# Performance work log

Measured on AMD Instinct MI355X. Metric: run time of the kernel, lower is better.

## Reference

```python
"""One inference step of a hybrid diffusion / flow-matching backbone (4 interleaved layers).

Layer i uses token mixer (i mod 2):
  0 -> bidirectional Hyena (order 2) gated long convolution via FFT
  1 -> grouped-query attention (per-head RMS-normed q/k, 2-D axial rotary on latent tokens,
       swept in 128-query blocks)
Every layer is followed by a dense SwiGLU FFN. Pre-RMSNorm + adaLN (shift, scale, gate from
SiLU(c) via a per-layer linear map) on every sub-layer; plain residual adds; one final RMSNorm.
Context tokens are an un-noised prefix processed with the SAME weights, modulated by c_ctx,
reading only context tokens. Latent tokens attend to latent + all context keys in one softmax;
the Hyena mixer treats context and latent as two separate sequences.

Inputs:
  x_prompt (BATCH, SEQ, D_MODEL)          context tokens of new requests (group i)
  x_sample (DEC_BATCH, DEC_SEQ, D_MODEL)  noisy latent tokens (group ii), grid width GRID_W
  cache_k  (DEC_BATCH, N_ATTN_LAYERS, PAST_LEN, N_KV_HEADS, HEAD_DIM)  cached context keys (normed, no rotary)
  cache_v  (DEC_BATCH, N_ATTN_LAYERS, PAST_LEN, N_KV_HEADS, HEAD_DIM)  cached context values
  c        (DEC_BATCH, D_MODEL)           conditioning vector of latent requests
  c_ctx    (D_MODEL,)                     learned constant conditioning of context tokens
  + weights
Outputs (tuple):
  y_prompt (BATCH, SEQ, D_MODEL)
  y_sample (DEC_BATCH, DEC_SEQ, D_MODEL)
  new_k    (BATCH, N_ATTN_LAYERS, SEQ, N_KV_HEADS, HEAD_DIM)
  new_v    (BATCH, N_ATTN_LAYERS, SEQ, N_KV_HEADS, HEAD_DIM)
"""
import math
import jax, jax.numpy as jnp
from jax import lax

D_MODEL = 1024
BATCH = 16
SEQ = 256
DEPTH = 4
DEC_BATCH = 4
DEC_SEQ = 1024
PAST_LEN = 512

GRID_W = 64
N_MIXERS = 2
N_HYENA_LAYERS = (DEPTH + N_MIXERS - 1) // N_MIXERS
N_ATTN_LAYERS = DEPTH // N_MIXERS
HEAD_DIM = 128
N_HEADS = D_MODEL // HEAD_DIM
N_KV_HEADS = 2
GROUP = N_HEADS // N_KV_HEADS
QKV_DIM = (N_HEADS + 2 * N_KV_HEADS) * HEAD_DIM
Q_BLOCK = 128
ROPE_THETA = 10000.0
D_FF = ((8 * D_MODEL + 3 * 256 - 1) // (3 * 256)) * 256
N_BANDS = 16
FILTER_EMB = 1 + 2 * N_BANDS
FILTER_HIDDEN = 64
DECAY_TARGET = 1e-2
FAST_DECAY_PCT = 0.3
SLOW_DECAY_PCT = 1.5
MIN_DECAY = math.log(DECAY_TARGET) / SLOW_DECAY_PCT
MAX_DECAY = math.log(DECAY_TARGET) / FAST_DECAY_PCT
EPS = 1e-6


def rmsnorm(x, g):
    x32 = x.astype(jnp.float32)
    y = x32 * lax.rsqrt(jnp.mean(x32 * x32, axis=-1, keepdims=True) + EPS)
    return (y * g.astype(jnp.float32)).astype(x.dtype)


def adaln(cond, w, b):
    m = jax.nn.silu(cond) @ w + b
    return jnp.split(m[..., None, :], 6, axis=-1)


def modulate(x, g, shift, scale):
    return rmsnorm(x, g) * (1.0 + scale) + shift


def short_conv3(z, w, b):
    zp = jnp.pad(z, ((0, 0), (1, 1), (0, 0)))
    return zp[:, :-2] * w[0] + zp[:, 1:-1] * w[1] + zp[:, 2:] * w[2] + b


def hyena_filters(L, w1, b1, freq, w2, b2, w3):
    f32 = jnp.float32
    t = jnp.arange(L, dtype=f32) / L
    bands = jnp.arange(1, N_BANDS + 1, dtype=f32)
    ang = 2.0 * math.pi * t[:, None] * bands[None, :]
    feats = jnp.concatenate([t[:, None], jnp.cos(ang), jnp.sin(ang)], axis=-1)
    freq = freq.astype(f32)
    h = jnp.sin(freq[0] * (feats @ w1.astype(f32) + b1.astype(f32)))
    h = jnp.sin(freq[1] * (h @ w2.astype(f32) + b2.astype(f32)))
    h = h @ w3.astype(f32)
    deltas = jnp.abs(jnp.linspace(MIN_DECAY, MAX_DECAY, D_MODEL, dtype=f32))
    window = jnp.exp(-t[:, None] * deltas[None, :])
    h_f = h[:, :D_MODEL] * window
    h_b = h[:, D_MODEL:] * window * (jnp.arange(L) > 0).astype(f32)[:, None]
    norm = jnp.sqrt(jnp.sum(h_f * h_f + h_b * h_b, axis=0, keepdims=True) + EPS)
    return h_f / norm, h_b / norm


def bidir_long_conv(u, h_f, h_b, bias):
    L = u.shape[1]
    n = 2 * L
    u32 = u.astype(jnp.float32)
    Hf = jnp.fft.rfft(h_f, n=n, axis=0)
    Hb = jnp.fft.rfft(h_b, n=n, axis=0)
    y_f = jnp.fft.irfft(jnp.fft.rfft(u32, n=n, axis=1) * Hf, n=n, axis=1)[:, :L]
    y_b = jnp.flip(jnp.fft.irfft(jnp.fft.rfft(jnp.flip(u32, axis=1), n=n, axis=1) * Hb, n=n, axis=1)[:, :L], axis=1)
    return (y_f + y_b + u32 * bias.astype(jnp.float32)).astype(u.dtype)


def hyena_mixer(h, w_in, conv_w, conv_b, f_w1, f_b1, f_freq, f_w2, f_b2, f_w3, bias, w_out):
    L = h.shape[1]
    z = short_conv3(h @ w_in, conv_w, conv_b)
    x0, x1, v = jnp.split(z, 3, axis=-1)
    h_f, h_b = hyena_filters(L, f_w1, f_b1, f_freq, f_w2, f_b2, f_w3)
    y = x0 * bidir_long_conv(x1 * v, h_f, h_b, bias)
    return y @ w_out


def qkv_heads(h, w_qkv, q_g, k_g):
    B, T, _ = h.shape
    qkv = h @ w_qkv
    q = qkv[..., :N_HEADS * HEAD_DIM].reshape(B, T, N_HEADS, HEAD_DIM)
    k = qkv[..., N_HEADS * HEAD_DIM:(N_HEADS + N_KV_HEADS) * HEAD_DIM].reshape(B, T, N_KV_HEADS, HEAD_DIM)
    v = qkv[..., (N_HEADS + N_KV_HEADS) * HEAD_DIM:].reshape(B, T, N_KV_HEADS, HEAD_DIM)
    return rmsnorm(q, q_g), rmsnorm(k, k_g), v


def axial_rope_tables(T):
    ROWS = T // GRID_W
    row = jnp.repeat(jnp.arange(ROWS), GRID_W).astype(jnp.float32)
    col = jnp.tile(jnp.arange(GRID_W), ROWS).astype(jnp.float32)
    half = HEAD_DIM // 2
    freqs = ROPE_THETA ** (-jnp.arange(0, half, 2, dtype=jnp.float32) / half)
    ang = jnp.concatenate([row[:, None] * freqs[None, :], col[:, None] * freqs[None, :]], axis=-1)
    return jnp.cos(ang), jnp.sin(ang)


def apply_rope(x, cos, sin):
    B, T, H, Dh = x.shape
    xr = x.astype(jnp.float32).reshape(B, T, H, Dh // 2, 2)
    a, b = xr[..., 0], xr[..., 1]
    c = cos[None, :, None, :]
    s = sin[None, :, None, :]
    out = jnp.stack([a * c - b * s, a * s + b * c], axis=-1)
    return out.reshape(B, T, H, Dh).astype(x.dtype)


def block_attention(q, k, v):
    B, Tq, _, _ = q.shape
    nblk = Tq // Q_BLOCK
    scale = HEAD_DIM ** -0.5
    qb = q.reshape(B, nblk, Q_BLOCK, N_KV_HEADS, GROUP, HEAD_DIM).swapaxes(0, 1)
    k32 = k.astype(jnp.float32)

    def one_block(qblk):
        s = jnp.einsum('bqkgd,bskd->bkgqs', qblk.astype(jnp.float32), k32) * scale
        p = jax.nn.softmax(s, axis=-1)
        return jnp.einsum('bkgqs,bskd->bqkgd', p.astype(v.dtype), v)

    o = lax.map(one_block, qb)
    return o.swapaxes(0, 1).reshape(B, Tq, N_HEADS * HEAD_DIM)


def swiglu(h, wg, wu, wd):
    return (jax.nn.silu(h @ wg) * (h @ wu)) @ wd


def setup_inputs(seed: int = 0) -> dict:
    key = jax.random.key(seed)
    ks = jax.random.split(key, 32)
    f32 = jnp.float32

    def nrm(k, shape, s):
        return jax.random.normal(k, shape, f32) * s

    D = D_MODEL
    NH, NA = N_HYENA_LAYERS, N_ATTN_LAYERS
    return {
        "x_prompt": nrm(ks[0], (BATCH, SEQ, D), 1.0),
        "x_sample": nrm(ks[1], (DEC_BATCH, DEC_SEQ, D), 1.0),
        "cache_k": nrm(ks[2], (DEC_BATCH, NA, PAST_LEN, N_KV_HEADS, HEAD_DIM), 1.0),
        "cache_v": nrm(ks[3], (DEC_BATCH, NA, PAST_LEN, N_KV_HEADS, HEAD_DIM), 1.0),
        "c": nrm(ks[4], (DEC_BATCH, D), 1.0),
        "c_ctx": nrm(ks[5], (D,), 1.0),
        "mod_w": nrm(ks[6], (DEPTH, D, 6 * D), 0.5 * D ** -0.5),
        "mod_b": nrm(ks[7], (DEPTH, 6 * D), 0.02),
        "norm_mix": 1.0 + nrm(ks[8], (DEPTH, D), 0.02),
        "norm_ffn": 1.0 + nrm(ks[9], (DEPTH, D), 0.02),
        "hy_w_in": nrm(ks[10], (NH, D, 3 * D), D ** -0.5),
        "hy_conv_w": nrm(ks[11], (NH, 3, 3 * D), 3 ** -0.5),
        "hy_conv_b": nrm(ks[12], (NH, 3 * D), 0.02),
        "hy_f_w1": nrm(ks[13], (NH, FILTER_EMB, FILTER_HIDDEN), FILTER_EMB ** -0.5),
        "hy_f_b1": nrm(ks[14], (NH, FILTER_HIDDEN), 0.02),
        "hy_f_freq": 1.0 + nrm(ks[15], (NH, 2, FILTER_HIDDEN), 0.02),
        "hy_f_w2": nrm(ks[16], (NH, FILTER_HIDDEN, FILTER_HIDDEN), FILTER_HIDDEN ** -0.5),
        "hy_f_b2": nrm(ks[17], (NH, FILTER_HIDDEN), 0.02),
        "hy_f_w3": nrm(ks[18], (NH, FILTER_HIDDEN, 2 * D), FILTER_HIDDEN ** -0.5),
        "hy_bias": nrm(ks[19], (NH, D), 0.1),
        "hy_w_out": nrm(ks[20], (NH, D, D), D ** -0.5),
        "at_w_qkv": nrm(ks[21], (NA, D, QKV_DIM), D ** -0.5),
        "at_q_norm": 1.0 + nrm(ks[22], (NA, HEAD_DIM), 0.02),
        "at_k_norm": 1.0 + nrm(ks[23], (NA, HEAD_DIM), 0.02),
        "at_w_out": nrm(ks[24], (NA, N_HEADS * HEAD_DIM, D), (N_HEADS * HEAD_DIM) ** -0.5),
        "ffn_w_gate": nrm(ks[25], (DEPTH, D, D_FF), D ** -0.5),
        "ffn_w_up": nrm(ks[26], (DEPTH, D, D_FF), D ** -0.5),
        "ffn_w_down": nrm(ks[27], (DEPTH, D_FF, D), D_FF ** -0.5),
        "final_norm": 1.0 + nrm(ks[28], (D,), 0.02),
    }


def reference(x_prompt, x_sample, cache_k, cache_v, c, c_ctx,
              mod_w, mod_b, norm_mix, norm_ffn,
              hy_w_in, hy_conv_w, hy_conv_b, hy_f_w1, hy_f_b1, hy_f_freq, hy_f_w2, hy_f_b2, hy_f_w3,
              hy_bias, hy_w_out,
              at_w_qkv, at_q_norm, at_k_norm, at_w_out,
              ffn_w_gate, ffn_w_up, ffn_w_down, final_norm):
    y_p = x_prompt
    y_s = x_sample
    cos_s, sin_s = axial_rope_tables(y_s.shape[1])
    new_k_list, new_v_list = [], []

    for i in range(DEPTH):
        sh_p, sc_p, g_p, sh2_p, sc2_p, g2_p = adaln(c_ctx, mod_w[i], mod_b[i])
        sh_s, sc_s, g_s, sh2_s, sc2_s, g2_s = adaln(c, mod_w[i], mod_b[i])
        h_p = modulate(y_p, norm_mix[i], sh_p, sc_p)
        h_s = modulate(y_s, norm_mix[i], sh_s, sc_s)
        j = i // N_MIXERS
        if i % N_MIXERS == 0:
            hy = (hy_w_in[j], hy_conv_w[j], hy_conv_b[j], hy_f_w1[j], hy_f_b1[j], hy_f_freq[j],
                  hy_f_w2[j], hy_f_b2[j], hy_f_w3[j], hy_bias[j], hy_w_out[j])
            m_p = hyena_mixer(h_p, *hy)
            m_s = hyena_mixer(h_s, *hy)
        else:
            q_p, k_p, v_p = qkv_heads(h_p, at_w_qkv[j], at_q_norm[j], at_k_norm[j])
            new_k_list.append(k_p)
            new_v_list.append(v_p)
            m_p = block_attention(q_p, k_p, v_p) @ at_w_out[j]
            q_s, k_s, v_s = qkv_heads(h_s, at_w_qkv[j], at_q_norm[j], at_k_norm[j])
            q_s = apply_rope(q_s, cos_s, sin_s)
            k_s = apply_rope(k_s, cos_s, sin_s)
            k_all = jnp.concatenate([k_s, cache_k[:, j]], axis=1)
            v_all = jnp.concatenate([v_s, cache_v[:, j]], axis=1)
            m_s = block_attention(q_s, k_all, v_all) @ at_w_out[j]
        y_p = y_p + g_p * m_p
        y_s = y_s + g_s * m_s
        f_p = modulate(y_p, norm_ffn[i], sh2_p, sc2_p)
        f_s = modulate(y_s, norm_ffn[i], sh2_s, sc2_s)
        y_p = y_p + g2_p * swiglu(f_p, ffn_w_gate[i], ffn_w_up[i], ffn_w_down[i])
        y_s = y_s + g2_s * swiglu(f_s, ffn_w_gate[i], ffn_w_up[i], ffn_w_down[i])

    y_prompt = rmsnorm(y_p, final_norm)
    y_sample = rmsnorm(y_s, final_norm)
    new_k = jnp.stack(new_k_list, axis=1)
    new_v = jnp.stack(new_v_list, axis=1)
    return (y_prompt, y_sample, new_k, new_v)
```

## Files before the change

kernel.hip:

```cpp
#include <hip/hip_runtime.h>
#include <hip/hip_cooperative_groups.h>
#include <cstdio>
#include <cstdint>
namespace cg = cooperative_groups;

typedef unsigned short bf16_t;
typedef short bf16x8 __attribute__((ext_vector_type(8)));
typedef float f32x4 __attribute__((ext_vector_type(4)));
typedef unsigned u32x4 __attribute__((ext_vector_type(4)));
typedef float f32x16 __attribute__((ext_vector_type(16)));

constexpr int D = 1024, MTOK = 8192, NPR = 4096;
constexpr int DFF = 2816, QKVD = 1536;
constexpr float EPS = 1e-6f;
constexpr float MIN_DECAY = -3.0701134573253944f, MAX_DECAY = -15.350567286626972f;

constexpr size_t MiB = 1u << 20;
constexpr size_t WS_MOD = 1 * MiB, WS_MODP = 2 * MiB, WS_FSQP = 6 * MiB, WS_RNORM = 7 * MiB, WS_FILT = 8 * MiB;
constexpr size_t WS_WIN = 28 * MiB, WS_WHO = 40 * MiB, WS_WQKV = 44 * MiB, WS_WAO = 50 * MiB, WS_WGU = 54 * MiB, WS_WDN = 98 * MiB;
constexpr size_t WS_Y = 120 * MiB, WS_XN = 152 * MiB, WS_R = 168 * MiB;
constexpr size_t WS_ZT = WS_R, WS_YG = WS_R + 48 * MiB, WS_P1 = WS_R + 64 * MiB;
constexpr size_t P1_HALF = (size_t)MTOK * D;
constexpr size_t WS_QKV = WS_R, WS_Q = WS_R + 24 * MiB, WS_KP = WS_R + 40 * MiB, WS_VP = WS_R + 42 * MiB, WS_O = WS_R + 44 * MiB;
constexpr size_t WS_H = WS_R;
constexpr size_t WS_KS = WS_R + 96 * MiB, WS_VS = WS_R + 102 * MiB, WS_FRG = WS_R + 108 * MiB, WS_END = WS_R + 130 * MiB;
constexpr size_t FRG_J = 11 * MiB / 2, FRG_L1 = (size_t)1024 * (4 * 256 + 40);
constexpr size_t FILT_J = 10 * MiB / 4;
constexpr size_t FILT_L1 = 1024 * 512;

constexpr int LDS_BYTES = 147456;

struct Params {
  const float* in[29];
  float* out;
  unsigned char* ws;
  int ph_lo, ph_hi;
};
typedef const __attribute__((address_space(4))) Params* KP;
enum { I_XP = 0, I_XS, I_CK, I_CV, I_C, I_CCTX, I_MODW, I_MODB, I_NMIX, I_NFFN, I_HWIN, I_HCW, I_HCB, I_FW1, I_FB1, I_FFREQ, I_FW2, I_FB2, I_FW3,
       I_HBIAS, I_HWOUT, I_WQKV, I_QN, I_KN, I_WAO, I_WG, I_WU, I_WD, I_FN };

__device__ __forceinline__ bf16_t f2bf(float f) { unsigned u = __float_as_uint(f); u += 0x7FFFu + ((u >> 16) & 1u); return (bf16_t)(u >> 16); }
__device__ __forceinline__ float bf2f(bf16_t b) { return __uint_as_float(((unsigned)b) << 16); }
__device__ __forceinline__ unsigned pack2(float lo, float hi) { return (unsigned)f2bf(lo) | ((unsigned)f2bf(hi) << 16); }
__device__ __forceinline__ float wave_sum(float v) {
#pragma unroll
  for (int o = 32; o >= 1; o >>= 1) v += __shfl_xor(v, o);
  return v;
}
__device__ __forceinline__ float wave_max(float v) {
#pragma unroll
  for (int o = 32; o >= 1; o >>= 1) v = fmaxf(v, __shfl_xor(v, o));
  return v;
}
__device__ __forceinline__ int tidx() { int t = threadIdx.x; asm volatile("" : "+v"(t)); return t; }
__device__ __forceinline__ int cond_of(int m) { return m < NPR ? 4 : ((m - NPR) >> 10); }
__device__ __forceinline__ float silu_f(float x) { return x / (1.f + expf(-x)); }
__device__ __forceinline__ float sin_rev(float r) { return __builtin_amdgcn_sinf(r - rintf(r)); }
__device__ __forceinline__ float cos_rev(float r) { return __builtin_amdgcn_cosf(r - rintf(r)); }
constexpr float INV_2PI = 0.15915494309189535f;

struct TileDesc { const float* src; bf16_t* dst; int K, N, k0, n0, mode; };
constexpr int H_WIN = 16 * 24, H_WHO = 16 * 8, H_WQKV = 16 * 12, H_WAO = 16 * 8, H_G = 2 * 16 * 22, H_DN = 2 * 44 * 8;
constexpr int NT_CVT_HALF = H_WIN + H_WHO + H_WQKV + H_WAO + 2 * H_G + H_DN;
__device__ __forceinline__ TileDesc cvt_decode(KP p, int t, int late) {
  TileDesc d;
  if (t < H_WIN) { const int l = late, r = t; d.src = p->in[I_HWIN] + (size_t)l * D * 3072; d.dst = (bf16_t*)(p->ws + WS_WIN) + (size_t)l * 3072 * D; d.K = D; d.N = 3072; d.k0 = (r / 24) * 64; d.n0 = (r % 24) * 128; d.mode = 0; return d; }
  t -= H_WIN;
  if (t < H_WHO) { const int l = late, r = t; d.src = p->in[I_HWOUT] + (size_t)l * D * D; d.dst = (bf16_t*)(p->ws + WS_WHO) + (size_t)l * D * D; d.K = D; d.N = D; d.k0 = (r / 8) * 64; d.n0 = (r % 8) * 128; d.mode = 0; return d; }
  t -= H_WHO;
  if (t < H_WQKV) { const int l = late, r = t; d.src = p->in[I_WQKV] + (size_t)l * D * QKVD; d.dst = (bf16_t*)(p->ws + WS_WQKV) + (size_t)l * QKVD * D; d.K = D; d.N = QKVD; d.k0 = (r / 12) * 64; d.n0 = (r % 12) * 128; d.mode = 0; return d; }
  t -= H_WQKV;
  if (t < H_WAO) { const int l = late, r = t; d.src = p->in[I_WAO] + (size_t)l * D * D; d.dst = (bf16_t*)(p->ws + WS_WAO) + (size_t)l * D * D; d.K = D; d.N = D; d.k0 = (r / 8) * 64; d.n0 = (r % 8) * 128; d.mode = 0; return d; }
  t -= H_WAO;
  if (t < 2 * H_G) { const int up = t >= H_G ? 1 : 0; t -= up * H_G; const int l = 2 * late + t / (16 * 22), r = t % (16 * 22);
    d.src = p->in[up ? I_WU : I_WG] + (size_t)l * D * DFF; d.dst = (bf16_t*)(p->ws + WS_WGU) + (size_t)l * 2 * DFF * D; d.K = D; d.N = DFF; d.k0 = (r / 22) * 64; d.n0 = (r % 22) * 128; d.mode = 1 + up; return d; }
  t -= 2 * H_G;
  { const int l = 2 * late + t / (44 * 8), r = t % (44 * 8); d.src = p->in[I_WD] + (size_t)l * DFF * D; d.dst = (bf16_t*)(p->ws + WS_WDN) + (size_t)l * D * DFF; d.K = DFF; d.N = D; d.k0 = (r / 8) * 64; d.n0 = (r % 8) * 128; d.mode = 0; return d; }
}
__device__ __forceinline__ void cvt_load(const TileDesc& d, int tid, f32x4 (&v)[4]) {
  const int r = tid >> 5, c4 = (tid & 31) * 4;
#pragma unroll
  for (int h = 0; h < 4; ++h) v[h] = *(const f32x4*)(d.src + (size_t)(d.k0 + r + 16 * h) * d.N + d.n0 + c4);
}
__device__ __forceinline__ void cvt_to_lds(float* tile, int tid, const f32x4 (&v)[4]) {
  const int r = tid >> 5, c4 = (tid & 31) * 4;
#pragma unroll
  for (int h = 0; h < 4; ++h) { float* q = tile + (r + 16 * h) * 129 + c4; q[0] = v[h][0]; q[1] = v[h][1]; q[2] = v[h][2]; q[3] = v[h][3]; }
}
__device__ __forceinline__ void cvt_store(const TileDesc& cur, const float* tile, int tid) {
  const int n = tid >> 2, kc = (tid & 3) * 16;
  u32x4 w0, w1;
  w0.x = pack2(tile[(kc + 0) * 129 + n], tile[(kc + 1) * 129 + n]); w0.y = pack2(tile[(kc + 2) * 129 + n], tile[(kc + 3) * 129 + n]);
  w0.z = pack2(tile[(kc + 4) * 129 + n], tile[(kc + 5) * 129 + n]); w0.w = pack2(tile[(kc + 6) * 129 + n], tile[(kc + 7) * 129 + n]);
  w1.x = pack2(tile[(kc + 8) * 129 + n], tile[(kc + 9) * 129 + n]); w1.y = pack2(tile[(kc + 10) * 129 + n], tile[(kc + 11) * 129 + n]);
  w1.z = pack2(tile[(kc + 12) * 129 + n], tile[(kc + 13) * 129 + n]); w1.w = pack2(tile[(kc + 14) * 129 + n], tile[(kc + 15) * 129 + n]);
  const int ng = cur.n0 + n;
  const int row = cur.mode == 0 ? ng : ((ng >> 7) * 256 + (ng & 127) + (cur.mode == 2 ? 128 : 0));
  bf16_t* o = cur.dst + (size_t)row * cur.K + cur.k0 + kc;
  *(u32x4*)o = w0; *(u32x4*)(o + 8) = w1;
}
__device__ void cvt_all(KP p, float* lds_f, int late, int start, int count, int stride) {
  const int tid = tidx();
  float* tileA = lds_f; float* tileB = lds_f + 64 * 129 + 64;
  if (count <= 0) return;
  TileDesc d0 = cvt_decode(p, start, late), d1 = d0;
  f32x4 va[4], vb[4];
  cvt_load(d0, tid, va);
  if (count > 1) { d1 = cvt_decode(p, start + stride, late); cvt_load(d1, tid, vb); }
  __syncthreads();
  for (int i = 0;; i += 2) {
    cvt_to_lds(tileA, tid, va);
    const TileDesc ca = d0;
    const bool hasA = i + 2 < count;
    if (hasA) { d0 = cvt_decode(p, start + (i + 2) * stride, late); cvt_load(d0, tid, va); }
    __syncthreads();
    cvt_store(ca, tileA, tid);
    if (i + 1 >= count) break;
    cvt_to_lds(tileB, tid, vb);
    const TileDesc cb = d1;
    const bool hasB = i + 3 < count;
    if (hasB) { d1 = cvt_decode(p, start + (i + 3) * stride, late); cvt_load(d1, tid, vb); }
    __syncthreads();
    cvt_store(cb, tileB, tid);
    if (!hasA) break;
  }
  __syncthreads();
}

constexpr int NT_MOD = 4 * 3 * 16;
__device__ void task_mod(KP p, int t, float* sl  , float* modp) {
  const int tid = tidx();
  const int l = t / 48, rem = t % 48, cb = rem / 16, kc = rem % 16;
  __syncthreads();
  if (tid < 320) {
    const int j = tid >> 6, k = kc * 64 + (tid & 63);
    const float x = j < 4 ? p->in[I_C][j * D + k] : p->in[I_CCTX][k];
    sl[tid] = silu_f(x);
  }
  __syncthreads();
  const int n = cb * 2048 + tid * 4;
  const float* w = p->in[I_MODW] + ((size_t)l * D + kc * 64) * 6144 + n;
  f32x4 a0 = {0.f, 0.f, 0.f, 0.f}, a1 = a0, a2 = a0, a3 = a0, a4 = a0;
#pragma unroll 8
  for (int k = 0; k < 64; ++k) {
    const f32x4 wv = *(const f32x4*)(w + (size_t)k * 6144);
    a0 += wv * sl[k]; a1 += wv * sl[64 + k]; a2 += wv * sl[128 + k]; a3 += wv * sl[192 + k]; a4 += wv * sl[256 + k];
  }
  float* o = modp + ((size_t)(kc * 4 + l) * 5) * 6144 + n;
  *(f32x4*)o = a0; *(f32x4*)(o + 6144) = a1; *(f32x4*)(o + 2 * 6144) = a2; *(f32x4*)(o + 3 * 6144) = a3; *(f32x4*)(o + 4 * 6144) = a4;
}

constexpr int NT_FILT = 320;
constexpr int FL_H1 = 0, FL_H2 = 4160, FL_W1 = 8320, FL_W2 = FL_W1 + 2112, FL_W3 = FL_W2 + 4096, FL_END = FL_W3 + 16384;
__device__ void task_filt(KP p, int t, float* fl) {
  const int tid = tidx(), lane = tid & 63, wid = __builtin_amdgcn_readfirstlane(tid >> 6);
  const int combo = t >> 3, nchunk = t & 7;
  const int j = combo / 20, r = combo % 20;
  const int lsel = r < 4 ? 0 : 1, tchunk = r < 4 ? r : r - 4, L = lsel ? 1024 : 256;
  const int tt = lane, tpos = tchunk * 64 + tt;
  const float tn = (float)tpos / (float)L;
  float* h1 = fl + FL_H1; float* h2 = fl + FL_H2; float* w1 = fl + FL_W1; float* w2 = fl + FL_W2; float* w3 = fl + FL_W3;
  const float* b1 = p->in[I_FB1] + j * 64; const float* fr = p->in[I_FFREQ] + j * 128; const float* b2 = p->in[I_FB2] + j * 64;
  __syncthreads();
  {
    const f32x4* g1 = (const f32x4*)(p->in[I_FW1] + (size_t)j * 33 * 64); const f32x4* g2 = (const f32x4*)(p->in[I_FW2] + (size_t)j * 64 * 64);
    const float* g3 = p->in[I_FW3] + (size_t)j * 64 * 2048 + nchunk * 256;
    for (int i = tid; i < 528; i += 512) ((f32x4*)w1)[i] = g1[i];
    for (int i = tid; i < 1024; i += 512) ((f32x4*)w2)[i] = g2[i];
#pragma unroll
    for (int h = 0; h < 8; ++h) { const int i = tid + 512 * h, v = i >> 6, c4 = (i & 63) * 4; *(f32x4*)(w3 + v * 256 + c4) = *(const f32x4*)(g3 + (size_t)v * 2048 + c4); }
  }
  __syncthreads();
  const int u0 = wid * 8;
  {
    float acc[8];
#pragma unroll
    for (int uu = 0; uu < 8; ++uu) acc[uu] = tn * w1[u0 + uu];
#pragma unroll 4
    for (int b = 1; b <= 16; ++b) {
      const float rev = tn * (float)b;
      const float cs = cos_rev(rev), sn = sin_rev(rev);
#pragma unroll
      for (int uu = 0; uu < 8; ++uu) acc[uu] += cs * w1[b * 64 + u0 + uu] + sn * w1[(16 + b) * 64 + u0 + uu];
    }
#pragma unroll
    for (int uu = 0; uu < 8; ++uu) h1[tt * 65 + u0 + uu] = sin_rev(INV_2PI * (fr[u0 + uu] * (acc[uu] + b1[u0 + uu])));
  }
  __syncthreads();
  {
    float acc[8];
#pragma unroll
    for (int uu = 0; uu < 8; ++uu) acc[uu] = 0.f;
#pragma unroll 8
    for (int v = 0; v < 64; ++v) {
      const float hv = h1[tt * 65 + v];
#pragma unroll
      for (int uu = 0; uu < 8; ++uu) acc[uu] += hv * w2[v * 64 + u0 + uu];
    }
#pragma unroll
    for (int uu = 0; uu < 8; ++uu) h2[tt * 65 + u0 + uu] = sin_rev(INV_2PI * (fr[64 + u0 + uu] * (acc[uu] + b2[u0 + uu])));
  }
  __syncthreads();
  float* fsq = (float*)(p->ws + WS_FSQP) + ((size_t)((j * 2 + lsel) * 16 + tchunk)) * 2048;
  const int nb = nchunk * 256 + wid * 32;
  float acc[32];
#pragma unroll
  for (int q = 0; q < 32; ++q) acc[q] = 0.f;
#pragma unroll 4
  for (int v = 0; v < 64; ++v) {
    const float hv = h2[tt * 65 + v];
    const float* wr = w3 + v * 256 + wid * 32;
#pragma unroll
    for (int q = 0; q < 32; ++q) acc[q] += hv * wr[q];
  }
#pragma unroll
  for (int q = 0; q < 32; ++q) {
    const int n = nb + q, c = n & 1023; const bool isb = n >= 1024;
    const float delta = fabsf(MIN_DECAY + (MAX_DECAY - MIN_DECAY) * ((float)c / 1023.f));
    float val = acc[q] * __expf(-tn * delta);
    if (isb && tpos == 0) val = 0.f;
    bf16_t* rec = (bf16_t*)(p->ws + WS_FRG) + (size_t)j * FRG_J + (lsel ? FRG_L1 : 0) + (size_t)c * (4 * L + 40);
    if (isb && tpos == 0) rec[0] = 0;
    else { const int i = isb ? (L + tpos) : (L - tpos); const bf16_t bv = f2bf(val); rec[i] = bv; rec[2 * L + 40 + i - 1] = bv; }
    acc[q] = val * val;
  }
  __syncthreads();
#pragma unroll
  for (int q = 0; q < 32; ++q) h1[(wid * 32 + q) * 65 + lane] = acc[q];
  __syncthreads();
  if (tid < 256) { float s = 0.f; for (int k = 0; k < 64; ++k) s += h1[tid * 65 + ((k + tid) & 63)]; fsq[nchunk * 256 + tid] = s; }
}

__device__ void phase_p0(KP p, unsigned char* lds) {
  float* fl = (float*)lds;
  const int G = gridDim.x, b = blockIdx.x, tid = tidx();
  for (int t = b; t < NT_FILT + NT_MOD / 2; t += G) {
    __syncthreads();
    if (t < NT_FILT) task_filt(p, t, fl);
    else task_mod(p, t - NT_FILT, fl, (float*)(p->ws + WS_ZT));
  }
  cvt_all(p, fl, 0, b, (NT_CVT_HALF - b + G - 1) / G, G);
  {
    bf16_t* KS = (bf16_t*)(p->ws + WS_KS); bf16_t* VS = (bf16_t*)(p->ws + WS_VS);
    const int n = 4 * 2 * 512 * 256;
    for (int i = b * 512 + tid; i < n; i += G * 512) {
      const int e = i & 255, pos = (i >> 8) & 511, j = (i >> 17) & 1, bb = i >> 18;
      const size_t o = ((size_t)(j * 4 + bb) * 1536 + 1024 + pos) * 256 + e;
      KS[o] = f2bf(p->in[I_CK][i]); VS[o] = f2bf(p->in[I_CV][i]);
    }
  }
}

__device__ void mod_finalize(KP p, int late, const float* MP) {
  const int G = gridDim.x, b = blockIdx.x, tid = tidx();
  float* MOD = (float*)(p->ws + WS_MOD);
  for (int i = late * (2 * 5 * 6144) + b * 512 + tid; i < (late + 1) * (2 * 5 * 6144); i += G * 512) {
    const int n = i % 6144, l = i / (5 * 6144);
    float s = p->in[I_MODB][l * 6144 + n];
#pragma unroll
    for (int kc = 0; kc < 16; ++kc) s += MP[(size_t)kc * (4 * 5 * 6144) + i];
    MOD[i] = s;
  }
}
__device__ void phase_p0b(KP p) {
  const int G = gridDim.x, b = blockIdx.x, tid = tidx();
  mod_finalize(p, 0, (const float*)(p->ws + WS_ZT));
  float* RN = (float*)(p->ws + WS_RNORM); const float* FS = (const float*)(p->ws + WS_FSQP);
  for (int i = b * 512 + tid; i < 4096; i += G * 512) {
    const int c = i & 1023, jl = i >> 10, nch = (jl & 1) ? 16 : 4;
    float s = 0.f;
    for (int ch = 0; ch < nch; ++ch) s += FS[((size_t)jl * 16 + ch) * 2048 + c] + FS[((size_t)jl * 16 + ch) * 2048 + 1024 + c];
    RN[i] = 1.f / sqrtf(s + EPS);
  }
}

__device__ void phase_nm(KP p, int layer, int which, bool addp) {
  const int lane = tidx() & 63, wid = tidx() >> 6;
  float* Y = (float*)(p->ws + WS_Y); const bf16_t* P1 = (const bf16_t*)(p->ws + WS_P1); bf16_t* XN = (bf16_t*)(p->ws + WS_XN);
  const float* g = p->in[which ? I_NFFN : I_NMIX] + layer * D;
  const int stride = gridDim.x * 8;
  for (int ma = blockIdx.x * 8 + wid; ma < MTOK; ma += 2 * stride) {
    const int mb = ma + stride; const bool hb = mb < MTOK;
    f32x4 v[2][4]; uint2 pa[2][4], pb[2][4];
#pragma unroll
    for (int r = 0; r < 2; ++r) {
      const int m = r == 0 ? ma : (hb ? mb : ma);
      const float* src = layer == 0 ? (m < NPR ? p->in[I_XP] + (size_t)m * D : p->in[I_XS] + (size_t)(m - NPR) * D) : Y + (size_t)m * D;
#pragma unroll
      for (int i = 0; i < 4; ++i) { v[r][i] = *(const f32x4*)(src + i * 256 + lane * 4);
        if (addp) { pa[r][i] = *(const uint2*)(P1 + (size_t)m * D + i * 256 + lane * 4); pb[r][i] = *(const uint2*)(P1 + P1_HALF + (size_t)m * D + i * 256 + lane * 4); } }
    }
#pragma unroll
    for (int r = 0; r < 2; ++r) if (r == 0 || hb) {
      const int m = r == 0 ? ma : mb;
      float ss = 0.f;
#pragma unroll
      for (int i = 0; i < 4; ++i) {
        if (addp) {
          v[r][i][0] += __uint_as_float(pa[r][i].x << 16) + __uint_as_float(pb[r][i].x << 16); v[r][i][1] += __uint_as_float(pa[r][i].x & 0xFFFF0000u) + __uint_as_float(pb[r][i].x & 0xFFFF0000u);
          v[r][i][2] += __uint_as_float(pa[r][i].y << 16) + __uint_as_float(pb[r][i].y << 16); v[r][i][3] += __uint_as_float(pa[r][i].y & 0xFFFF0000u) + __uint_as_float(pb[r][i].y & 0xFFFF0000u);
          *(f32x4*)(Y + (size_t)m * D + i * 256 + lane * 4) = v[r][i]; }
        ss += v[r][i][0] * v[r][i][0] + v[r][i][1] * v[r][i][1] + v[r][i][2] * v[r][i][2] + v[r][i][3] * v[r][i][3]; }
      ss = wave_sum(ss);
      const float rs = rsqrtf(ss * (1.f / D) + EPS);
      const float* mod = (const float*)(p->ws + WS_MOD) + (size_t)(layer * 5 + cond_of(m)) * 6144 + which * 3072;
#pragma unroll
      for (int i = 0; i < 4; ++i) {
        const int k = i * 256 + lane * 4;
        const f32x4 gg = *(const f32x4*)(g + k), sh = *(const f32x4*)(mod + k), sc = *(const f32x4*)(mod + 1024 + k);
        float o[4];
#pragma unroll
        for (int e = 0; e < 4; ++e) o[e] = (v[r][i][e] * rs * gg[e]) * (1.f + sc[e]) + sh[e];
        uint2 w; w.x = pack2(o[0], o[1]); w.y = pack2(o[2], o[3]);
        *(uint2*)(XN + (size_t)m * D + k) = w;
      }
    }
  }
}

__device__ void phase_final(KP p) {
  const int lane = tidx() & 63, wid = tidx() >> 6;
  const float* Y = (const float*)(p->ws + WS_Y);
  const float* g = p->in[I_FN];
  for (int m = blockIdx.x * 8 + wid; m < MTOK; m += gridDim.x * 8) {
    const float* y = Y + (size_t)m * D;
    f32x4 v[4]; float ss = 0.f;
#pragma unroll
    for (int i = 0; i < 4; ++i) { v[i] = *(const f32x4*)(y + i * 256 + lane * 4);
      { const bf16_t* P1 = (const bf16_t*)(p->ws + WS_P1); const uint2 pa = *(const uint2*)(P1 + (size_t)m * D + i * 256 + lane * 4), pb = *(const uint2*)(P1 + P1_HALF + (size_t)m * D + i * 256 + lane * 4);
        v[i][0] += __uint_as_float(pa.x << 16) + __uint_as_float(pb.x << 16); v[i][1] += __uint_as_float(pa.x & 0xFFFF0000u) + __uint_as_float(pb.x & 0xFFFF0000u);
        v[i][2] += __uint_as_float(pa.y << 16) + __uint_as_float(pb.y << 16); v[i][3] += __uint_as_float(pa.y & 0xFFFF0000u) + __uint_as_float(pb.y & 0xFFFF0000u); }
      ss += v[i][0] * v[i][0] + v[i][1] * v[i][1] + v[i][2] * v[i][2] + v[i][3] * v[i][3]; }
    ss = wave_sum(ss);
    const float r = rsqrtf(ss * (1.f / D) + EPS);
#pragma unroll
    for (int i = 0; i < 4; ++i) {
      const int k = i * 256 + lane * 4;
      const f32x4 gg = *(const f32x4*)(g + k);
      f32x4 o; o[0] = v[i][0] * r * gg[0]; o[1] = v[i][1] * r * gg[1]; o[2] = v[i][2] * r * gg[2]; o[3] = v[i][3] * r * gg[3];
      *(f32x4*)(p->out + (size_t)m * D + k) = o;
    }
  }
}


namespace pg8 {
#define PG8_LAS __attribute__((address_space(3)))
constexpr int BM = 256, BK = 64, HALF = 128, HTB = HALF * BK * 2, STAGE_BYTES = 8 * HTB, NXCD = 8, WGM = 8;
__host__ __device__ __forceinline__ int lds_byte(int r, int c) { const int st = (r >> 4) * 2 + (c >> 5), rr = r & 15, cc = c & 31, ob = rr * 64 + cc * 2; return st * 1024 + (ob ^ (((ob >> 9) & 1) << 5)); }
__host__ __device__ __forceinline__ void stage_rc(int b, int& R, int& C) { const int st = b / 1024, sb = b % 1024, swz = sb ^ (((sb >> 9) & 1) << 5); R = (st >> 1) * 16 + swz / 64; C = (st & 1) * 32 + (swz % 64) / 2; }
__host__ __device__ __forceinline__ int perm32(int rho) { const int n = rho >> 4, i = rho & 15; return 8 * (i >> 2) + 4 * n + (i & 3); }
struct Unit { int pm, pn, ks; };
struct Gemm { const bf16_t* A; const bf16_t* Bt; int M, N, K, ld; };
struct StaticOrder {
    int nM, nN, nwg, G, c, KS;
    __device__ void init(int M, int N, int KS_, int G_, int c_) { nM = M / BM; KS = KS_; nN = (N / BM) * KS_; nwg = nM * nN; G = G_; c = c_; }
    __device__ bool next(int i, Unit& u) const {
        const long L = (long)i * G + c; if (L >= nwg) return false;
        int wgid = (int)L; { const int q = nwg / NXCD, r = nwg % NXCD, xcd = wgid % NXCD, off = wgid / NXCD; wgid = (xcd < r ? xcd * (q + 1) : r * (q + 1) + (xcd - r) * q) + off; }
        const int nig = WGM * nN, gid = wgid / nig, fm = gid * WGM, gsz = (nM - fm) < WGM ? (nM - fm) : WGM;
        u.pm = fm + ((wgid % nig) % gsz); const int pn2 = (wgid % nig) / gsz; u.pn = pn2 / KS; u.ks = pn2 % KS; return true;
    }
    __device__ __forceinline__ void a_ready(const Unit&) const {}
    __device__ __forceinline__ void done(const Unit&) const {}
};
__device__ __forceinline__ unsigned cvt_pk_bf16(float lo, float hi) { unsigned r; asm volatile("v_cvt_pk_bf16_f32 %0, %1, %2" : "=v"(r) : "v"(lo), "v"(hi)); return r; }
struct EpiBf16 {
    static constexpr bool PERM = true, AFTER_DRAIN = false;
    bf16_t* O; int ldc;
    __device__ __forceinline__ void operator()(const f32x4 (&acc)[2][2][4][2], const Unit& u, int wr, int wc, int fr, int fq) const {
        const int row0 = u.pm * BM + wr * 64 + fr, col0 = u.pn * BM + wc * 32 + 8 * fq;
#pragma unroll
        for (int ai = 0; ai < 2; ++ai)
#pragma unroll
            for (int m = 0; m < 4; ++m) { bf16_t* rowp = O + (size_t)(row0 + ai * HALF + m * 16) * ldc + col0;
#pragma unroll
                for (int bj = 0; bj < 2; ++bj) { const f32x4 v0 = acc[ai][bj][m][0], v1 = acc[ai][bj][m][1];
                    u32x4 w; w.x = cvt_pk_bf16(v0[0], v0[1]); w.y = cvt_pk_bf16(v0[2], v0[3]); w.z = cvt_pk_bf16(v1[0], v1[1]); w.w = cvt_pk_bf16(v1[2], v1[3]);
                    *(u32x4*)(rowp + bj * HALF) = w; } }
    }
};
struct EpiSwiglu {
    static constexpr bool PERM = true, AFTER_DRAIN = false;
    bf16_t* H;
    __device__ __forceinline__ void operator()(const f32x4 (&acc)[2][2][4][2], const Unit& u, int wr, int wc, int fr, int fq) const {
        const int row0 = u.pm * BM + wr * 64 + fr, col0 = u.pn * HALF + wc * 32 + 8 * fq;
#pragma unroll
        for (int ai = 0; ai < 2; ++ai)
#pragma unroll
            for (int m = 0; m < 4; ++m) {
                float h[8];
#pragma unroll
                for (int n = 0; n < 2; ++n)
#pragma unroll
                    for (int e = 0; e < 4; ++e) { const float gv = acc[ai][0][m][n][e], uv = acc[ai][1][m][n][e]; h[4 * n + e] = gv * __builtin_amdgcn_rcpf(1.f + __expf(-gv)) * uv; }
                u32x4 w; w.x = cvt_pk_bf16(h[0], h[1]); w.y = cvt_pk_bf16(h[2], h[3]); w.z = cvt_pk_bf16(h[4], h[5]); w.w = cvt_pk_bf16(h[6], h[7]);
                *(u32x4*)(H + (size_t)(row0 + ai * HALF + m * 16) * DFF + col0) = w; }
    }
};
struct EpiGate {
    static constexpr bool PERM = true, AFTER_DRAIN = false;
    bf16_t* P; const float* gate;
    __device__ __forceinline__ void operator()(const f32x4 (&acc)[2][2][4][2], const Unit& u, int wr, int wc, int fr, int fq) const {
        const int row0 = u.pm * BM + wr * 64 + fr, col0 = u.pn * BM + wc * 32 + 8 * fq;
        bf16_t* const dstb = P + (size_t)u.ks * P1_HALF;
#pragma unroll
        for (int ai = 0; ai < 2; ++ai)
#pragma unroll
            for (int m = 0; m < 4; ++m) { const int row = row0 + ai * HALF + m * 16; const float* gp = gate + cond_of(row) * 6144 + col0; bf16_t* rowp = dstb + (size_t)row * D + col0;
#pragma unroll
                for (int bj = 0; bj < 2; ++bj) { const f32x4 v0 = acc[ai][bj][m][0] * *(const f32x4*)(gp + bj * HALF), v1 = acc[ai][bj][m][1] * *(const f32x4*)(gp + bj * HALF + 4);
                    u32x4 w; w.x = cvt_pk_bf16(v0[0], v0[1]); w.y = cvt_pk_bf16(v0[2], v0[3]); w.z = cvt_pk_bf16(v1[0], v1[1]); w.w = cvt_pk_bf16(v1[2], v1[3]);
                    *(u32x4*)(rowp + bj * HALF) = w; } }
    }
};
template <class Epi, class Sched, bool ALIGN_EPI = false, bool SP2 = false>
__device__ __forceinline__ void gemm_phase(PG8_LAS unsigned char* lds, const Gemm g, const Sched& S, const Epi& E) {
    int tid_ = tidx();
    const int tid = tid_, wid = __builtin_amdgcn_readfirstlane(tid >> 6), lane = tid & 63, wr = wid >> 2, wc = wid & 3, fr = lane & 15, fq = lane >> 4;
    const int K = g.ld, nt = g.K / BK;
    unsigned voffA[2], voffB[2];
#pragma unroll
    for (int i = 0; i < 2; ++i) { int R, C; stage_rc(tid * 16 + i * 8192, R, C); const int Rb = Epi::PERM ? ((R & ~31) + perm32(R & 31)) : R;
        voffA[i] = (unsigned)(R * K + C) * 2u; voffB[i] = (unsigned)(Rb * K + C) * 2u; }
    const size_t kstep = (size_t)(BK * 2);
    const size_t hstep = (size_t)HALF * K * 2;
    const size_t tstep = 2 * hstep;
    const unsigned ldsw = (unsigned)wid * 1024u;
    const int aoff = lds_byte(wr * 64 + fr, fq * 8), boff = lds_byte(wc * 32 + fr, fq * 8);
#define PG8_SA(b, h) (((b) * 2 + (h)) * HTB)
#define PG8_SB(b, h) ((4 + (b) * 2 + (h)) * HTB)
#define PG8_STAGE(bufoff, gbase, voff) do { _Pragma("unroll") for (int _i = 0; _i < 2; ++_i) \
        __builtin_amdgcn_global_load_lds((const unsigned*)((const char*)(gbase) + (voff)[_i]), (PG8_LAS unsigned*)(lds + (bufoff) + ldsw + _i * 8192), 16, 0, 0); } while (0)
#define PG8_LDA(dst, b, h) do { _Pragma("unroll") for (int m = 0; m < 4; ++m) _Pragma("unroll") for (int k = 0; k < 2; ++k) dst[m][k] = *(const PG8_LAS bf16x8*)(lds + PG8_SA(b, h) + aoff + m * 2048 + k * 1024); } while (0)
#define PG8_LDB(dst, b, h) do { _Pragma("unroll") for (int n = 0; n < 2; ++n) _Pragma("unroll") for (int k = 0; k < 2; ++k) dst[n][k] = *(const PG8_LAS bf16x8*)(lds + PG8_SB(b, h) + boff + n * 2048 + k * 1024); } while (0)
#define PG8_MMA(ai, bj, At, Bt) do { __builtin_amdgcn_s_setprio(1); _Pragma("unroll") for (int m = 0; m < 4; ++m) _Pragma("unroll") for (int n = 0; n < 2; ++n) _Pragma("unroll") for (int k = 0; k < 2; ++k) \
        acc[ai][bj][m][n] = __builtin_amdgcn_mfma_f32_16x16x32_bf16(Bt[n][k], At[m][k], acc[ai][bj][m][n], 0, 0, 0); __builtin_amdgcn_s_setprio(0); } while (0)
#define PG8_WAIT_V(n) asm volatile("s_waitcnt vmcnt(" #n ")" ::: "memory")
#define PG8_WAIT_L(n) asm volatile("s_waitcnt lgkmcnt(" #n ")" ::: "memory")
#define PG8_BAR __builtin_amdgcn_s_barrier()
#define PG8_SCHED __builtin_amdgcn_sched_barrier(0)
    Unit cur, nxt; int ui = 0;
    if (!S.next(0, cur)) return;
    f32x4 acc[2][2][4][2];
#pragma unroll
    for (int a = 0; a < 2; ++a)
#pragma unroll
        for (int b = 0; b < 2; ++b)
#pragma unroll
            for (int m = 0; m < 4; ++m)
#pragma unroll
                for (int n = 0; n < 2; ++n) acc[a][b][m][n] = (f32x4){0.f, 0.f, 0.f, 0.f};
    bf16x8 At[4][2], B0[2][2], B1[2][2];
    const size_t ksb = (size_t)g.K * 2; const char* cA = (const char*)g.A + (size_t)cur.pm * tstep + cur.ks * ksb; const char* cB = (const char*)g.Bt + (size_t)cur.pn * tstep + cur.ks * ksb;
    S.a_ready(cur);
    if constexpr (SP2) {
        PG8_STAGE(PG8_SB(0, 0), cB, voffB); PG8_STAGE(PG8_SB(0, 1), cB + hstep, voffB); PG8_STAGE(PG8_SA(0, 0), cA, voffA); PG8_STAGE(PG8_SA(0, 1), cA + hstep, voffA);
        if (wr == 1) PG8_BAR;
        PG8_WAIT_V(2); PG8_BAR;
        PG8_STAGE(PG8_SB(1, 0), cB + kstep, voffB); PG8_STAGE(PG8_SA(1, 0), cA + kstep, voffA); PG8_STAGE(PG8_SB(1, 1), cB + hstep + kstep, voffB);
        PG8_WAIT_V(6); PG8_BAR;
    } else {
        PG8_STAGE(PG8_SB(0, 0), cB, voffB); PG8_STAGE(PG8_SA(0, 0), cA, voffA); PG8_STAGE(PG8_SB(0, 1), cB + hstep, voffB); PG8_STAGE(PG8_SA(0, 1), cA + hstep, voffA);
        if (wr == 1) PG8_BAR;
        PG8_WAIT_V(4); PG8_BAR;
        PG8_STAGE(PG8_SB(1, 0), cB + kstep, voffB); PG8_STAGE(PG8_SA(1, 0), cA + kstep, voffA); PG8_STAGE(PG8_SB(1, 1), cB + hstep + kstep, voffB);
        PG8_WAIT_V(6); PG8_BAR;
    }
    for (;;) {
        const bool has_next = S.next(ui + 1, nxt);
        const char* nA = has_next ? (const char*)g.A + (size_t)nxt.pm * tstep + nxt.ks * ksb : cA; const char* nB = has_next ? (const char*)g.Bt + (size_t)nxt.pn * tstep + nxt.ks * ksb : cB;
        for (int t = 0; t < nt; t += 2) {
            const bool last = (t == nt - 2);
            const char* a1 = cA + (size_t)(t + 1) * kstep;
            const char* a2 = last ? nA : cA + (size_t)(t + 2) * kstep; const char* b2 = last ? nB : cB + (size_t)(t + 2) * kstep;
            const char* a3 = a2 + kstep; const char* b3 = b2 + kstep;
            if (last && has_next) S.a_ready(nxt);
            if constexpr (SP2) {
            PG8_LDB(B0, 0, 0); PG8_LDB(B1, 0, 1); PG8_SCHED; PG8_LDA(At, 0, 0); PG8_STAGE(PG8_SA(1, 1), a1 + hstep, voffA);
            PG8_WAIT_V(8); PG8_WAIT_L(0); PG8_BAR; PG8_MMA(0, 0, At, B0); PG8_MMA(0, 1, At, B1); PG8_BAR; PG8_SCHED;
            PG8_LDA(At, 0, 1); PG8_STAGE(PG8_SB(0, 0), b2, voffB); PG8_STAGE(PG8_SB(0, 1), b2 + hstep, voffB); PG8_STAGE(PG8_SA(0, 0), a2, voffA);
            PG8_WAIT_V(8); PG8_WAIT_L(0); PG8_BAR; PG8_MMA(1, 0, At, B0); PG8_MMA(1, 1, At, B1); PG8_BAR; PG8_SCHED;
            PG8_LDB(B0, 1, 0); PG8_LDB(B1, 1, 1); PG8_SCHED; PG8_LDA(At, 1, 0); PG8_STAGE(PG8_SA(0, 1), a2 + hstep, voffA);
            PG8_WAIT_V(8); PG8_WAIT_L(0); PG8_BAR; PG8_MMA(0, 0, At, B0); PG8_MMA(0, 1, At, B1); PG8_BAR; PG8_SCHED;
            PG8_LDA(At, 1, 1); PG8_STAGE(PG8_SB(1, 0), b3, voffB); PG8_STAGE(PG8_SB(1, 1), b3 + hstep, voffB); PG8_STAGE(PG8_SA(1, 0), a3, voffA);
            PG8_WAIT_V(8); PG8_WAIT_L(0); PG8_BAR; PG8_MMA(1, 0, At, B0); PG8_MMA(1, 1, At, B1); PG8_BAR; PG8_SCHED;
            } else {
            PG8_LDB(B0, 0, 0); PG8_SCHED; PG8_LDA(At, 0, 0); PG8_STAGE(PG8_SA(1, 1), a1 + hstep, voffA);
            PG8_WAIT_L(8); PG8_BAR; PG8_WAIT_L(0); PG8_MMA(0, 0, At, B0); PG8_BAR; PG8_SCHED;
            PG8_LDB(B1, 0, 1); PG8_STAGE(PG8_SB(0, 0), b2, voffB);
            PG8_BAR; PG8_WAIT_L(0); PG8_MMA(0, 1, At, B1); PG8_BAR;
            PG8_LDA(At, 0, 1); PG8_STAGE(PG8_SA(0, 0), a2, voffA);
            PG8_BAR; PG8_WAIT_L(0); PG8_MMA(1, 0, At, B0); PG8_BAR; PG8_SCHED;
            PG8_STAGE(PG8_SB(0, 1), b2 + hstep, voffB);
            PG8_WAIT_V(6); PG8_BAR; PG8_MMA(1, 1, At, B1); PG8_BAR;
            PG8_LDB(B0, 1, 0); PG8_SCHED; PG8_LDA(At, 1, 0); PG8_STAGE(PG8_SA(0, 1), a2 + hstep, voffA);
            PG8_WAIT_L(8); PG8_BAR; PG8_WAIT_L(0); PG8_MMA(0, 0, At, B0); PG8_BAR; PG8_SCHED;
            PG8_LDB(B1, 1, 1); PG8_STAGE(PG8_SB(1, 0), b3, voffB);
            PG8_BAR; PG8_WAIT_L(0); PG8_MMA(0, 1, At, B1); PG8_BAR;
            PG8_LDA(At, 1, 1); PG8_STAGE(PG8_SA(1, 0), a3, voffA);
            PG8_BAR; PG8_WAIT_L(0); PG8_MMA(1, 0, At, B0); PG8_BAR; PG8_SCHED;
            PG8_STAGE(PG8_SB(1, 1), b3 + hstep, voffB);
            PG8_WAIT_V(6); PG8_BAR; PG8_MMA(1, 1, At, B1); PG8_BAR;
            }
        }
        if constexpr (ALIGN_EPI) { if (wr == 0) PG8_BAR; }
        if constexpr (!Epi::AFTER_DRAIN) { E(acc, cur, wr, wc, fr, fq); S.done(cur); }
        if (!has_next) break;
#pragma unroll
        for (int a = 0; a < 2; ++a)
#pragma unroll
            for (int b = 0; b < 2; ++b)
#pragma unroll
                for (int m = 0; m < 4; ++m)
#pragma unroll
                    for (int n = 0; n < 2; ++n) acc[a][b][m][n] = (f32x4){0.f, 0.f, 0.f, 0.f};
        cur = nxt; cA = nA; cB = nB; ++ui;
        if constexpr (ALIGN_EPI) { if (wr == 1) PG8_BAR; }
    }
    PG8_WAIT_V(0);
    if constexpr (!ALIGN_EPI) { if (wr == 0) PG8_BAR; }
    PG8_BAR;
    if constexpr (Epi::AFTER_DRAIN) { E.fused(acc, cur, wr, wc, fr, fq, lds, wid, lane); S.done(cur); }
#undef PG8_SA
#undef PG8_SB
#undef PG8_STAGE
#undef PG8_LDA
#undef PG8_LDB
#undef PG8_MMA
#undef PG8_WAIT_V
#undef PG8_WAIT_L
#undef PG8_BAR
#undef PG8_SCHED
}
}

template <class Epi>
__device__ __forceinline__ void gemm_run(unsigned char* lds, const bf16_t* A, const bf16_t* Bt, int M, int N, int Ktot, int KS, const Epi& E) {
    pg8::StaticOrder S; S.init(M, N, KS, (int)gridDim.x, (int)blockIdx.x);
    pg8::Gemm g; g.A = A; g.Bt = Bt; g.M = M; g.N = N; g.K = Ktot / KS; g.ld = Ktot;
    __syncthreads();
    pg8::gemm_phase<Epi, pg8::StaticOrder, true, true>((PG8_LAS unsigned char*)lds, g, S, E);
    __syncthreads();
}


#define LDSP __attribute__((address_space(3)))
constexpr int LC_FR = 0, LC_U = 66176, LC_X0 = LC_U + 20480, LC_S = LC_X0 + 20480, LC_Z = LC_S + 17408;
struct LcUnit { int lsel, L, P, REC, c0, m0; };
__device__ __forceinline__ LcUnit lc_unit(int q) {
  LcUnit u; u.lsel = q < 512 ? 1 : 0; const int qq = q & 511; u.c0 = (qq >> 2) * 8; u.m0 = ((u.lsel ? 4 : 0) + (qq & 3)) * 1024;
  u.L = u.lsel ? 1024 : 256; u.P = u.L >> 5; u.REC = 4 * u.L + 40; return u;
}
__device__ void phase_lc(KP p, int j, unsigned char* lds_) {
  LDSP unsigned char* lds = (LDSP unsigned char*)lds_;
  const int tid = tidx(), lane = tid & 63, wid = tid >> 6, n = lane & 31, hi = lane >> 5;
  const bf16_t* ZT = (const bf16_t*)(p->ws + WS_ZT); bf16_t* YG = (bf16_t*)(p->ws + WS_YG);
  const float* cw = p->in[I_HCW] + (size_t)j * 3 * 3072; const float* cb = p->in[I_HCB] + (size_t)j * 3072;
  u32x4 fr[9], zr[2][3]; float zh[2][3][2];
#define LC_PREFETCH(U) do { \
    const u32x4* src_ = (const u32x4*)((const bf16_t*)(p->ws + WS_FRG) + (size_t)j * FRG_J + ((U).lsel ? FRG_L1 : 0) + (size_t)(U).c0 * (U).REC); \
    _Pragma("unroll") for (int i_ = 0; i_ < 9; ++i_) if (i_ * 512 + tid < (U).REC) fr[i_] = src_[i_ * 512 + tid]; \
    _Pragma("unroll") for (int tk_ = 0; tk_ < 2; ++tk_) { const int task_ = tid + 512 * tk_, ch_ = task_ >> 7, tok0_ = (task_ & 127) * 8; \
      const bool first_ = (tok0_ & ((U).L - 1)) == 0, last_ = ((tok0_ + 8) & ((U).L - 1)) == 0; \
      _Pragma("unroll") for (int part_ = 0; part_ < 3; ++part_) { const bf16_t* z_ = ZT + (size_t)(part_ * 1024 + (U).c0 + ch_) * MTOK + (U).m0 + tok0_; \
        zr[tk_][part_] = *(const u32x4*)z_; zh[tk_][part_][0] = first_ ? 0.f : bf2f(z_[-1]); zh[tk_][part_][1] = last_ ? 0.f : bf2f(z_[8]); } } } while (0)
  int q = blockIdx.x;
  if (q >= 1024) return;
  LcUnit cur = lc_unit(q);
  LC_PREFETCH(cur);
  for (;;) {
    const int L = cur.L, P = cur.P, REC = cur.REC, c0 = cur.c0, lsel = cur.lsel; const size_t m0 = (size_t)cur.m0;
    __syncthreads();
    {
      LDSP u32x4* dst = (LDSP u32x4*)(lds + LC_FR);
#pragma unroll
      for (int i = 0; i < 9; ++i) if (i * 512 + tid < REC) dst[i * 512 + tid] = fr[i];
#pragma unroll
      for (int tk = 0; tk < 2; ++tk) {
        const int task = tid + 512 * tk, ch = task >> 7, tok0 = (task & 127) * 8;
        float sc[3][8];
#pragma unroll
        for (int part = 0; part < 3; ++part) {
          const int chn = part * 1024 + c0 + ch;
          const u32x4 w = zr[tk][part];
          float zv[10];
          zv[0] = zh[tk][part][0]; zv[9] = zh[tk][part][1];
          zv[1] = __uint_as_float(w.x << 16); zv[2] = __uint_as_float(w.x & 0xFFFF0000u); zv[3] = __uint_as_float(w.y << 16); zv[4] = __uint_as_float(w.y & 0xFFFF0000u);
          zv[5] = __uint_as_float(w.z << 16); zv[6] = __uint_as_float(w.z & 0xFFFF0000u); zv[7] = __uint_as_float(w.w << 16); zv[8] = __uint_as_float(w.w & 0xFFFF0000u);
          const float w0 = cw[chn], w1 = cw[3072 + chn], w2 = cw[2 * 3072 + chn], bb = cb[chn];
#pragma unroll
          for (int i = 0; i < 8; ++i) sc[part][i] = zv[i] * w0 + zv[i + 1] * w1 + zv[i + 2] * w2 + bb;
        }
        u32x4 xo, uo;
        xo.x = pack2(sc[0][0], sc[0][1]); xo.y = pack2(sc[0][2], sc[0][3]); xo.z = pack2(sc[0][4], sc[0][5]); xo.w = pack2(sc[0][6], sc[0][7]);
        uo.x = pack2(sc[1][0] * sc[2][0], sc[1][1] * sc[2][1]); uo.y = pack2(sc[1][2] * sc[2][2], sc[1][3] * sc[2][3]);
        uo.z = pack2(sc[1][4] * sc[2][4], sc[1][5] * sc[2][5]); uo.w = pack2(sc[1][6] * sc[2][6], sc[1][7] * sc[2][7]);
        const int po = (ch * 1280 + tok0 + 8 * (tok0 >> 5)) * 2;
        *(LDSP u32x4*)(lds + LC_U + po) = uo; *(LDSP u32x4*)(lds + LC_X0 + po) = xo;
      }
    }
    if (tid < 4) ((LDSP unsigned*)(lds + LC_Z))[tid] = 0u;
    __syncthreads();
    const int qn = q + gridDim.x; const bool has = qn < 1024;
    LcUnit nxt = cur;
    if (has) { nxt = lc_unit(qn); LC_PREFETCH(nxt); }
    f32x16 acc;
#pragma unroll
    for (int r = 0; r < 16; ++r) acc[r] = 0.f;
    {
      const int par = n & 1;
      LDSP const unsigned char* fa = lds + LC_FR + wid * (REC * 2) + (par ? (2 * L + 40) * 2 : 0) + 2 * (L - n - par + 8 * hi);
      LDSP const unsigned char* ub = lds + LC_U + wid * 2560 + (40 * n + 8 * hi) * 2;
      const int ti = n & (P - 1);
#define LC_LOAD(s_, AW, BF) do { const int dl_ = ((s_) >> 1) - (P - 1), ks_ = (s_) & 1; \
        LDSP const volatile unsigned* ap_ = (LDSP const volatile unsigned*)(fa + 2 * (-32 * dl_ + 16 * ks_)); \
        AW.x = ap_[0]; AW.y = ap_[1]; AW.z = ap_[2]; AW.w = ap_[3]; \
        LDSP const unsigned char* bp_ = ((unsigned)(ti - dl_) < (unsigned)P) ? (ub + (-40 * dl_ + 16 * ks_) * 2) : (lds + LC_Z); \
        BF = *(LDSP const volatile bf16x8*)bp_; } while (0)
      const int nsteps = 2 * (2 * P - 1);
      u32x4 a0, a1; bf16x8 b0, b1;
      LC_LOAD(0, a0, b0);
      for (int s2 = 0; s2 < nsteps; s2 += 2) {
        LC_LOAD(s2 + 1, a1, b1);
        acc = __builtin_amdgcn_mfma_f32_32x32x16_bf16(__builtin_bit_cast(bf16x8, a0), b0, acc, 0, 0, 0);
        if (s2 + 2 < nsteps) LC_LOAD(s2 + 2, a0, b0);
        acc = __builtin_amdgcn_mfma_f32_32x32x16_bf16(__builtin_bit_cast(bf16x8, a1), b1, acc, 0, 0, 0);
      }
#undef LC_LOAD
    }
    {
      const float rn = ((const float*)(p->ws + WS_RNORM))[(j * 2 + lsel) * 1024 + c0 + wid], bs = p->in[I_HBIAS][j * D + c0 + wid];
      LDSP const bf16_t* uu = (LDSP const bf16_t*)(lds + LC_U) + wid * 1280 + 40 * n;
      LDSP const bf16_t* xx = (LDSP const bf16_t*)(lds + LC_X0) + wid * 1280 + 40 * n;
      LDSP bf16_t* so = (LDSP bf16_t*)(lds + LC_S) + wid * 1088 + 34 * n;
#pragma unroll
      for (int r = 0; r < 16; ++r) {
        const int row = (r & 3) + 8 * (r >> 2) + 4 * hi;
        const float y = acc[r] * rn + bf2f(uu[row]) * bs;
        so[row] = f2bf(bf2f(xx[row]) * y);
      }
    }
    __syncthreads();
    for (int tok = tid; tok < 1024; tok += 512) {
      LDSP const bf16_t* so = (LDSP const bf16_t*)(lds + LC_S) + tok + 2 * (tok >> 5);
      u32x4 w;
      w.x = (unsigned)so[0] | ((unsigned)so[1088] << 16); w.y = (unsigned)so[2 * 1088] | ((unsigned)so[3 * 1088] << 16);
      w.z = (unsigned)so[4 * 1088] | ((unsigned)so[5 * 1088] << 16); w.w = (unsigned)so[6 * 1088] | ((unsigned)so[7 * 1088] << 16);
      *(u32x4*)(YG + (m0 + tok) * D + c0) = w;
    }
    if (!has) break;
    cur = nxt; q = qn;
  }
#undef LC_PREFETCH
  __syncthreads();
}

__device__ void phase_qkvpost(KP p, int j) {
  const int lane = tidx() & 63, wid = tidx() >> 6;
  const unsigned* QKV = (const unsigned*)(p->ws + WS_QKV);
  unsigned* Q = (unsigned*)(p->ws + WS_Q); unsigned* KP = (unsigned*)(p->ws + WS_KP); unsigned* VP = (unsigned*)(p->ws + WS_VP);
  unsigned* KS = (unsigned*)(p->ws + WS_KS) + (size_t)j * 4 * 1536 * 128; unsigned* VS = (unsigned*)(p->ws + WS_VS) + (size_t)j * 4 * 1536 * 128;
  const float* qn = p->in[I_QN] + j * 128; const float* kn = p->in[I_KN] + j * 128;
  float* newk = p->out + (size_t)2 * NPR * D; float* newv = newk + (size_t)16 * 2 * 256 * 256;
  const float qg0 = qn[2 * lane], qg1 = qn[2 * lane + 1], kg0 = kn[2 * lane], kg1 = kn[2 * lane + 1];
  const float freq = exp2f(-(float)(lane & 31) * 0.41524101186092029f);
  for (int m = blockIdx.x * 8 + wid; m < MTOK; m += gridDim.x * 8) {
    const bool smp = m >= NPR;
    float cs = 1.f, sn = 0.f;
    if (smp) { const int t = (m - NPR) & 1023; const float pos = (float)(lane < 32 ? (t >> 6) : (t & 63)); const float rev = (pos * freq) * INV_2PI; cs = cos_rev(rev); sn = sin_rev(rev); }
#pragma unroll
    for (int s = 0; s < 12; ++s) {
      const unsigned raw = QKV[(size_t)m * 768 + s * 64 + lane];
      float x0 = __uint_as_float(raw << 16), x1 = __uint_as_float(raw & 0xFFFF0000u);
      if (s < 10) {
        const float ss = wave_sum(x0 * x0 + x1 * x1);
        const float r = rsqrtf(ss * (1.f / 128.f) + EPS);
        x0 = x0 * r * (s < 8 ? qg0 : kg0); x1 = x1 * r * (s < 8 ? qg1 : kg1);
        if (smp) { const float a = x0, b = x1; x0 = a * cs - b * sn; x1 = a * sn + b * cs; }
      }
      const unsigned w = pack2(x0, x1);
      if (s < 8) Q[(size_t)m * 512 + s * 64 + lane] = w;
      else {
        const int kv = (s - 8) & 1; const bool isk = s < 10;
        if (!smp) {
          (isk ? KP : VP)[(size_t)m * 128 + kv * 64 + lane] = w;
          const int b = m >> 8, t = m & 255;
          float* o = (isk ? newk : newv) + ((((size_t)b * 2 + j) * 256 + t) * 2 + kv) * 128 + 2 * lane;
          o[0] = x0; o[1] = x1;
        } else {
          const int b = (m - NPR) >> 10, t = (m - NPR) & 1023;
          (isk ? KS : VS)[((size_t)b * 1536 + t) * 128 + kv * 64 + lane] = w;
        }
      }
    }
  }
}


namespace att {
typedef unsigned short bf16;
constexpr int   D = 128, NW = 8, QBLK = 32, KVBLK = 64;
constexpr float SCALE = 0.088388347648318440f;
constexpr float THR = 8.f;
constexpr int SDEPTH = 2;
constexpr int LDQ = 1024, LDK = 256, LDO = 1024;
constexpr size_t SHM_V = KVBLK * D * 2, SHM_K = KVBLK * D * 2, SHM_ATTN = 2 * SHM_V + 2 * SHM_K + NW * 64 * 4;

using s16x4  = __attribute__((ext_vector_type(4))) short;
using f32x16 = __attribute__((ext_vector_type(16))) float;
using f32x8  = __attribute__((ext_vector_type(8))) float;

#define KSWZ(row, colB) ((row) * 256 + ((colB) ^ (((row) & 7) << 4)))
#define SBAR() __builtin_amdgcn_sched_barrier(0)
__device__ __forceinline__ int crow(int r, int hi) { return (r & 3) + 8 * (r >> 2) + 4 * hi; }
__device__ __forceinline__ unsigned cvtpk(float lo, float hi) {
  unsigned r; asm volatile("v_cvt_pk_bf16_f32 %0, %1, %2" : "=v"(r) : "v"(lo), "v"(hi)); return r;
}
template <typename TIn> struct Stage;
template <> struct Stage<bf16>  { using T = bf16x8;
  __device__ static __forceinline__ T ld8(const bf16* p) { return *reinterpret_cast<const bf16x8*>(p); }
  __device__ static __forceinline__ bf16x8 tobf(T x) { return x; } };
template <> struct Stage<float> { using T = f32x8;
  __device__ static __forceinline__ T ld8(const float* p) { return *reinterpret_cast<const f32x8*>(p); }
  __device__ static __forceinline__ bf16x8 tobf(T x) {
    u32x4 w = {cvtpk(x[0], x[1]), cvtpk(x[2], x[3]), cvtpk(x[4], x[5]), cvtpk(x[6], x[7])}; return *reinterpret_cast<bf16x8*>(&w); } };

__device__ __forceinline__ void partialSM(f32x16& p0, f32x16& p1, float& m_reg, float& mn, float& alpha) {
  constexpr float C = SCALE * 1.4426950408889634f;
  float pmax = p0[0]; for (int r = 1; r < 16; ++r) pmax = fmaxf(pmax, p0[r]); for (int r = 0; r < 16; ++r) pmax = fmaxf(pmax, p1[r]);
  { auto rr = __builtin_amdgcn_permlane32_swap(__float_as_uint(pmax), __float_as_uint(pmax), false, false);
    pmax = fmaxf(__uint_as_float(rr[0]), __uint_as_float(rr[1])); }
  if (__builtin_expect(__all(pmax - m_reg <= THR / SCALE), 1)) { mn = m_reg; alpha = 1.f; }
  else { mn = fmaxf(m_reg, pmax); alpha = __builtin_amdgcn_exp2f((m_reg - mn) * C); m_reg = mn; }
  float mnC = -mn * C;
  for (int r = 0; r < 16; ++r) p0[r] = fmaf(p0[r], C, mnC); for (int r = 0; r < 16; ++r) p1[r] = fmaf(p1[r], C, mnC);
  for (int r = 0; r < 16; ++r) p0[r] = __builtin_amdgcn_exp2f(p0[r]);
}
__device__ __forceinline__ void finishSM(f32x16& p0, f32x16& p1, float alpha, float& l_reg, bf16x8& pa0, bf16x8& pa1, bf16x8& pa2, bf16x8& pa3) {
  for (int r = 0; r < 16; ++r) p1[r] = __builtin_amdgcn_exp2f(p1[r]);
  float ps = 0; for (int r = 0; r < 16; ++r) ps += p0[r]; for (int r = 0; r < 16; ++r) ps += p1[r];
  { auto rr = __builtin_amdgcn_permlane32_swap(__float_as_uint(ps), __float_as_uint(ps), false, false);
    ps = __uint_as_float(rr[0]) + __uint_as_float(rr[1]); }
  l_reg = l_reg * alpha + ps;
#define PK4(P, BASE, OUT) do { unsigned a0 = cvtpk(P[BASE + 0], P[BASE + 1]), a1 = cvtpk(P[BASE + 2], P[BASE + 3]);   \
    unsigned b0 = cvtpk(P[BASE + 4], P[BASE + 5]), b1 = cvtpk(P[BASE + 6], P[BASE + 7]);                              \
    auto r0 = __builtin_amdgcn_permlane32_swap(a0, b0, false, false); auto r1 = __builtin_amdgcn_permlane32_swap(a1, b1, false, false); \
    u32x4 w = {r0[0], r1[0], r0[1], r1[1]}; OUT = *reinterpret_cast<bf16x8*>(&w); } while (0)
  PK4(p0, 0, pa0); PK4(p0, 8, pa1); PK4(p1, 0, pa2); PK4(p1, 8, pa3);
#undef PK4
}
__device__ __forceinline__ void qkt(f32x16& p0, f32x16& p1, const bf16* Ks, const bf16x8* qr, int r32, int hi) {
  p0 = f32x16{}; p1 = f32x16{};
  for (int d0 = 0; d0 < 8; ++d0) { int cb = (d0 * 16 + hi * 8) * 2;
    bf16x8 b0 = *reinterpret_cast<const bf16x8*>((const char*)Ks + KSWZ(r32, cb));
    bf16x8 b1 = *reinterpret_cast<const bf16x8*>((const char*)Ks + KSWZ(32 + r32, cb));
    p0 = __builtin_amdgcn_mfma_f32_32x32x16_bf16(b0, qr[d0], p0, 0, 0, 0);
    p1 = __builtin_amdgcn_mfma_f32_32x32x16_bf16(b1, qr[d0], p1, 0, 0, 0); }
}
__device__ __forceinline__ int v_st(int k, int c) { const int kk = (k & ~0xC) | ((k & 4) << 1) | ((k & 8) >> 1); return ((kk >> 3) * 4 + (c >> 5)) * 512 + ((kk & 7) * 32 + (c & 31)) * 2; }
__device__ __forceinline__ int v_rd_base(int lane) { return ((lane & 3) << 3) | (((lane >> 2) & 3) << 6) | (((lane >> 4) & 1) << 5) | (((lane >> 5) & 1) << 8); }
constexpr int v_rd_off(int d0, int ks, int half) { return d0 * 512 + ks * 4096 + half * 2048; }
template <int OFF> __device__ __forceinline__ s16x4 tr_read(int vb) {
  s16x4 r; asm volatile("ds_read_b64_tr_b16 %0, %1 offset:%2" : "=&v"(r) : "v"(vb), "i"(OFF) : "memory"); return r;
}
template <int D0> __device__ __forceinline__ void pv_one(f32x16& od, int vb, bf16x8 pa0, bf16x8 pa1, bf16x8 pa2, bf16x8 pa3) {
  const s16x4 l0 = tr_read<v_rd_off(D0, 0, 0)>(vb), h0 = tr_read<v_rd_off(D0, 0, 1)>(vb), l1 = tr_read<v_rd_off(D0, 1, 0)>(vb), h1 = tr_read<v_rd_off(D0, 1, 1)>(vb);
  const s16x4 l2 = tr_read<v_rd_off(D0, 2, 0)>(vb), h2 = tr_read<v_rd_off(D0, 2, 1)>(vb), l3 = tr_read<v_rd_off(D0, 3, 0)>(vb), h3 = tr_read<v_rd_off(D0, 3, 1)>(vb);
  asm volatile("s_waitcnt lgkmcnt(0)" ::: "memory"); SBAR();
#define PK(L, H) (bf16x8){L[0], L[1], L[2], L[3], H[0], H[1], H[2], H[3]}
  od = __builtin_amdgcn_mfma_f32_32x32x16_bf16(pa0, PK(l0, h0), od, 0, 0, 0);
  od = __builtin_amdgcn_mfma_f32_32x32x16_bf16(pa1, PK(l1, h1), od, 0, 0, 0);
  od = __builtin_amdgcn_mfma_f32_32x32x16_bf16(pa2, PK(l2, h2), od, 0, 0, 0);
  od = __builtin_amdgcn_mfma_f32_32x32x16_bf16(pa3, PK(l3, h3), od, 0, 0, 0);
#undef PK
}
__device__ __forceinline__ void pv_d0(f32x16* o, int vb, bf16x8 pa0, bf16x8 pa1, bf16x8 pa2, bf16x8 pa3) {
  pv_one<0>(o[0], vb, pa0, pa1, pa2, pa3); pv_one<1>(o[1], vb, pa0, pa1, pa2, pa3); pv_one<2>(o[2], vb, pa0, pa1, pa2, pa3); pv_one<3>(o[3], vb, pa0, pa1, pa2, pa3);
}

template <typename TQ>
__device__ __forceinline__ void attn_dense_body(const TQ* __restrict__ Qb, const bf16* __restrict__ Kh, const bf16* __restrict__ Vh,
                                                bf16* __restrict__ Ob, int seq, char* lds) {
  using St = Stage<bf16>; using SQ = Stage<TQ>;
  const int tid = tidx(), wid = tid >> 6, lane = tid & 63, r32 = lane & 31, hi = lane >> 5;
  bf16* V_lds = (bf16*)lds; bf16* K_lds = (bf16*)(lds + 2 * SHM_V);
  float* ws = (float*)(lds + 2 * SHM_V + 2 * SHM_K) + wid * 64; float* li_l = ws; float* al_l = ws + 32;
  float m_reg = -1e30f, l_reg = 0; f32x16 o[4] = {}; bf16x8 qr[8];
  const TQ* Qw = Qb + (long)(wid * QBLK + r32) * LDQ + hi * 8;
#pragma unroll
  for (int d0 = 0; d0 < 8; ++d0) qr[d0] = SQ::tobf(SQ::ld8(Qw + d0 * 16));
  const int sr = tid >> 4, sc = (tid & 15) * 8, vst0 = v_st(sr, sc), vst1 = v_st(32 + sr, sc);
  const int vb0 = (int)(uintptr_t)V_lds + v_rd_base(lane);
  struct { typename St::T vs0, vs1, ks0, ks1; } sr_[SDEPTH];
#define SLOAD(i, k0) do { sr_[i].vs0 = St::ld8(&Vh[(long)((k0) + sr) * LDK + sc]); sr_[i].vs1 = St::ld8(&Vh[(long)((k0) + 32 + sr) * LDK + sc]); \
    sr_[i].ks0 = St::ld8(&Kh[(long)((k0) + sr) * LDK + sc]); sr_[i].ks1 = St::ld8(&Kh[(long)((k0) + 32 + sr) * LDK + sc]); } while (0)
#define SWRITE(b, i) do { *(bf16x8*)((char*)V_lds + (b) * SHM_V + vst0) = St::tobf(sr_[i].vs0);          \
    *(bf16x8*)((char*)V_lds + (b) * SHM_V + vst1) = St::tobf(sr_[i].vs1); int kc = sc * 2;               \
    *(bf16x8*)((char*)K_lds + (b) * SHM_K + KSWZ(sr, kc)) = St::tobf(sr_[i].ks0);                       \
    *(bf16x8*)((char*)K_lds + (b) * SHM_K + KSWZ(32 + sr, kc)) = St::tobf(sr_[i].ks1); } while (0)
#define SWAIT() do { if constexpr (SDEPTH == 2) asm volatile("s_waitcnt vmcnt(4)" ::: "memory"); else asm volatile("s_waitcnt vmcnt(0)" ::: "memory"); } while (0)
#define RESC(a) do { if (__any((a) < 1.f)) { if (hi == 0) al_l[r32] = (a); asm volatile("s_waitcnt lgkmcnt(0)" ::: "memory"); \
    for (int d = 0; d < 4; ++d) for (int r = 0; r < 16; ++r) o[d][r] *= al_l[crow(r, hi)]; } } while (0)
  f32x16 pA0, pA1, pB0, pB1; float mnA, mnB, alA, alB; bf16x8 pa0, pa1, pa2, pa3; const int NT = seq / KVBLK;
  constexpr int SE = 0, SO = SDEPTH - 1;
  SLOAD(SE, 0); asm volatile("s_waitcnt vmcnt(0)" ::: "memory"); SWRITE(0, SE); __syncthreads();
  qkt(pA0, pA1, K_lds, qr, r32, hi); partialSM(pA0, pA1, m_reg, mnA, alA);
  SLOAD(SO, KVBLK); if constexpr (SDEPTH == 2) { if (2 < NT) SLOAD(SE, 2 * KVBLK); }
  SWAIT(); SWRITE(1, SO); __syncthreads();
  for (int j = 1; j + 1 < NT; j += 2) {
    SBAR(); qkt(pB0, pB1, (bf16*)((char*)K_lds + SHM_K), qr, r32, hi);
    finishSM(pA0, pA1, alA, l_reg, pa0, pa1, pa2, pa3); SBAR();
    SLOAD(SO, (j + SDEPTH) * KVBLK); SBAR();
    pv_d0(o, vb0, pa0, pa1, pa2, pa3); partialSM(pB0, pB1, m_reg, mnB, alB);
    __syncthreads(); SWAIT(); SWRITE(0, SE);
    RESC(alB); __syncthreads();
    SBAR(); qkt(pA0, pA1, K_lds, qr, r32, hi);
    finishSM(pB0, pB1, alB, l_reg, pa0, pa1, pa2, pa3); SBAR();
    if (SDEPTH == 1 || j + 3 < NT) SLOAD(SE, (j + 1 + SDEPTH) * KVBLK); SBAR();
    pv_d0(o, vb0 + (int)SHM_V, pa0, pa1, pa2, pa3); partialSM(pA0, pA1, m_reg, mnA, alA);
    __syncthreads(); SWAIT(); SWRITE(1, SO);
    RESC(alA); __syncthreads();
  }
  SBAR(); qkt(pB0, pB1, (bf16*)((char*)K_lds + SHM_K), qr, r32, hi);
  finishSM(pA0, pA1, alA, l_reg, pa0, pa1, pa2, pa3); SBAR();
  pv_d0(o, vb0, pa0, pa1, pa2, pa3); partialSM(pB0, pB1, m_reg, mnB, alB);
  __syncthreads(); RESC(alB);
  finishSM(pB0, pB1, alB, l_reg, pa0, pa1, pa2, pa3); SBAR();
  pv_d0(o, vb0 + (int)SHM_V, pa0, pa1, pa2, pa3);
  if (hi == 0) li_l[r32] = l_reg; asm volatile("s_waitcnt lgkmcnt(0)" ::: "memory");
  float rli[16];
#pragma unroll
  for (int r = 0; r < 16; ++r) rli[r] = __builtin_amdgcn_rcpf(li_l[crow(r, hi)]);
  bf16* Ow = Ob + (long)(wid * QBLK) * LDO;
#pragma unroll
  for (int r = 0; r < 16; ++r) { int orow = crow(r, hi);
    for (int d0 = 0; d0 < 4; ++d0) Ow[(long)orow * LDO + d0 * 32 + r32] = f2bf(o[d0][r] * rli[r]); }
#undef SLOAD
#undef SWRITE
#undef SWAIT
#undef RESC
}
}

__device__ void phase_att(KP p, int j, unsigned char* lds) {
  const bf16_t* Q = (const bf16_t*)(p->ws + WS_Q); bf16_t* O = (bf16_t*)(p->ws + WS_O);
  const bf16_t* KP = (const bf16_t*)(p->ws + WS_KP); const bf16_t* VP = (const bf16_t*)(p->ws + WS_VP);
  const bf16_t* KS = (const bf16_t*)(p->ws + WS_KS) + (size_t)j * 4 * 1536 * 256; const bf16_t* VS = (const bf16_t*)(p->ws + WS_VS) + (size_t)j * 4 * 1536 * 256;
  for (int u = blockIdx.x; u < 256; u += gridDim.x) {
    __syncthreads();
    if (u < 128) {
      const int qb = u & 3, h = (u >> 2) & 7, b = u >> 5, kv = h >> 2;
      const size_t row0 = (size_t)NPR + b * 1024 + qb * 256, kb = ((size_t)b * 1536) * 256 + kv * 128;
      att::attn_dense_body<att::bf16>(Q + row0 * D + h * 128, KS + kb, VS + kb, O + row0 * D + h * 128, 1536, (char*)lds);
    } else {
      const int h = (u - 128) & 7, b = (u - 128) >> 3, kv = h >> 2;
      const size_t row0 = (size_t)b * 256, kb = row0 * 256 + kv * 128;
      att::attn_dense_body<att::bf16>(Q + row0 * D + h * 128, KP + kb, VP + kb, O + row0 * D + h * 128, 256, (char*)lds);
    }
  }
  __syncthreads();
  if (j == 0) {
    for (int w = (int)((blockIdx.x + gridDim.x - (128 % gridDim.x)) % gridDim.x); w < 128; w += gridDim.x)
      cvt_all(p, (float*)lds, 1, w * 23, 23, 1);
    __syncthreads();
  }
}

__device__ void qkv_idle_work(KP p, unsigned char* lds) {
  const int G = (int)gridDim.x, b = (int)blockIdx.x, first = G > 192 ? 192 : 0, nw = G - first;
  if (b >= first) for (int t = b - first; t < 96; t += nw) task_mod(p, 96 + t, (float*)lds, (float*)(p->ws + WS_FILT));
  __syncthreads();
}

#define XB_TMO      128
#define XB_XCNT(j)  (256  + 64 * (j))
#define XB_XSUB(j)  (1280 + 64 * (j))
#define XB_XGEN(j)  (2304 + 64 * (j))
#define XB_TOP      3328
#define XB_TOPGEN   3392
#define XCD_BAR_WORDS 3456
#define XB_SPIN_CAP (1u << 18)
#define LAS __attribute__((address_space(3)))

__device__ __forceinline__ unsigned xb_ld(unsigned* p)              { return __hip_atomic_load(p, __ATOMIC_RELAXED, __HIP_MEMORY_SCOPE_AGENT); }
__device__ __forceinline__ unsigned xb_add(unsigned* p, unsigned v) { return __hip_atomic_fetch_add(p, v, __ATOMIC_RELAXED, __HIP_MEMORY_SCOPE_AGENT); }
__device__ __forceinline__ unsigned xb_xcc_id() { return (unsigned)__builtin_amdgcn_s_getreg((3 << 11) | 20) & 0xFu; }
#define XB_SPIN(cond, bar) do { unsigned _sp = 0; while (cond) { __builtin_amdgcn_s_sleep(1); \
    if ((++_sp & 255u) == 0u) { if (xb_ld(&(bar)[XB_TMO])) break; if (_sp > XB_SPIN_CAP) { atomicAdd(&(bar)[XB_TMO], 1u); break; } } } } while (0)

struct XcdBarrier {
    unsigned* bar; unsigned x;
    volatile LAS unsigned* st;
};

__device__ __forceinline__ XcdBarrier xcd_barrier_post(unsigned* bar, volatile LAS unsigned* st) {
    XcdBarrier b; b.bar = bar; b.x = xb_xcc_id(); b.st = st;
    if (threadIdx.x == 0) (void)xb_add(&bar[XB_XCNT(b.x)], 1u);
    return b;
}
__device__ __forceinline__ void xcd_barrier_complete(unsigned* bar, unsigned x, unsigned& nloc, unsigned& nx) {
    const unsigned G = gridDim.x * gridDim.y * gridDim.z;
    unsigned sum, cnt, mine, sp = 0u;
    for (;;) {
        sum = 0u; cnt = 0u; mine = 0u;
#pragma unroll
        for (unsigned j = 0; j < 16; ++j) { const unsigned c = xb_ld(&bar[XB_XCNT(j)]); sum += c; cnt += (c > 0u) ? 1u : 0u; mine = (j == x) ? c : mine; }
        if (sum == G) break;
        __builtin_amdgcn_s_sleep(1);
        if ((++sp & 255u) == 0u) { if (xb_ld(&bar[XB_TMO])) break; if (sp > XB_SPIN_CAP) { atomicAdd(&bar[XB_TMO], 1u); break; } }
    }
    nloc = mine > 0u ? mine : 1u; nx = cnt > 0u ? cnt : 1u;
}

__device__ __forceinline__ void xcd_barrier(const XcdBarrier& b) {
    asm volatile("s_waitcnt vmcnt(0)" ::: "memory");
    __syncthreads();
    if (threadIdx.x == 0) {
        unsigned* bar = b.bar;
        __builtin_amdgcn_s_waitcnt(0);
        unsigned nloc = b.st[0], nx = b.st[1];
        if (nloc == 0u) { xcd_barrier_complete(bar, b.x, nloc, nx); b.st[0] = nloc; b.st[1] = nx; }
        const unsigned old = xb_add(&bar[XB_XSUB(b.x)], 1u);
        const unsigned gen = old / nloc;
        if (old + 1u == (gen + 1u) * nloc) {
            __builtin_amdgcn_fence(__ATOMIC_RELEASE, "agent");
            asm volatile("s_waitcnt vmcnt(0)" ::: "memory");
            const unsigned og = xb_add(&bar[XB_TOP], 1u);
            const unsigned tg = og / nx;
            if (og + 1u == (tg + 1u) * nx) xb_add(&bar[XB_TOPGEN], 1u);
            else XB_SPIN(xb_ld(&bar[XB_TOPGEN]) == tg, bar);
            __builtin_amdgcn_fence(__ATOMIC_ACQUIRE, "agent");
            xb_add(&bar[XB_XGEN(b.x)], 1u);
            asm volatile("s_waitcnt vmcnt(0)" ::: "memory");
        } else {
            XB_SPIN(xb_ld(&bar[XB_XGEN(b.x)]) == gen, bar);
            __builtin_amdgcn_fence(__ATOMIC_ACQUIRE, "agent");
            asm volatile("s_waitcnt vmcnt(0)" ::: "memory");
        }
    }
    __syncthreads();
}

__global__ void __launch_bounds__(512, 2) mega(Params pv) {
  extern __shared__ __attribute__((aligned(16))) unsigned char lds[];
  cg::grid_group grid = cg::this_grid();
  volatile LAS unsigned* xst = (volatile LAS unsigned*)((LAS unsigned char*)lds + (LDS_BYTES - 16));
  if (threadIdx.x < 4) xst[threadIdx.x] = 0u;
  __syncthreads();
  (void)xcd_barrier_post((unsigned*)((KP)__builtin_amdgcn_kernarg_segment_ptr())->ws, xst);
#define XN ((bf16_t*)(p->ws + WS_XN))
#define MOD ((const float*)(p->ws + WS_MOD))
#define XBAR() do { XcdBarrier b_; b_.bar = (unsigned*)KPARAMS()->ws; b_.x = xb_xcc_id(); b_.st = xst; xcd_barrier(b_); } while (0)
#define KPARAMS() ({ unsigned long long a_ = (unsigned long long)__builtin_amdgcn_kernarg_segment_ptr(); asm volatile("" : "+s"(a_)); (KP)a_; })
#define RUN(stmt) do { int lv = l; asm volatile("" : "+s"(lv)); const int jv = lv >> 1; (void)jv; const KP p = KPARAMS(); stmt; XBAR(); } while (0)
  { const KP p = KPARAMS(); phase_p0(p, lds); if (p->ph_lo != 0) grid.sync(); }
  XBAR();
  { const KP p = KPARAMS(); phase_p0b(p); }
  XBAR();
#pragma unroll 1
  for (int l = 0; l < 4; ++l) {
    RUN(phase_nm(p, lv, 0, lv > 0));
    if ((l & 1) == 0) {
      RUN(gemm_run(lds, (const bf16_t*)(p->ws + WS_WIN) + (size_t)jv * 3072 * D, XN, 3072, MTOK, D, 1, pg8::EpiBf16{(bf16_t*)(p->ws + WS_ZT), MTOK}));
      RUN(phase_lc(p, jv, lds));
      RUN(gemm_run(lds, (const bf16_t*)(p->ws + WS_YG), (const bf16_t*)(p->ws + WS_WHO) + (size_t)jv * D * D, MTOK, D, D, 2, pg8::EpiGate{(bf16_t*)(p->ws + WS_P1), MOD + (size_t)lv * 5 * 6144 + 2048}));
    } else {
      RUN({ gemm_run(lds, XN, (const bf16_t*)(p->ws + WS_WQKV) + (size_t)jv * QKVD * D, MTOK, QKVD, D, 1, pg8::EpiBf16{(bf16_t*)(p->ws + WS_QKV), QKVD}); if (lv == 1) qkv_idle_work(p, lds); });
      RUN(phase_qkvpost(p, jv));
      RUN(phase_att(p, jv, lds));
      RUN(gemm_run(lds, (const bf16_t*)(p->ws + WS_O), (const bf16_t*)(p->ws + WS_WAO) + (size_t)jv * D * D, MTOK, D, D, 2, pg8::EpiGate{(bf16_t*)(p->ws + WS_P1), MOD + (size_t)lv * 5 * 6144 + 2048}));
    }
    RUN({ phase_nm(p, lv, 1, true); if (lv == 1) mod_finalize(p, 1, (const float*)(p->ws + WS_FILT)); });
    RUN(gemm_run(lds, XN, (const bf16_t*)(p->ws + WS_WGU) + (size_t)lv * 2 * DFF * D, MTOK, 2 * DFF, D, 1, pg8::EpiSwiglu{(bf16_t*)(p->ws + WS_H)}));
    RUN(gemm_run(lds, (const bf16_t*)(p->ws + WS_H), (const bf16_t*)(p->ws + WS_WDN) + (size_t)lv * D * DFF, MTOK, D, DFF, 2, pg8::EpiGate{(bf16_t*)(p->ws + WS_P1), MOD + (size_t)lv * 5 * 6144 + 5 * 1024}));
  }
  { const KP p = KPARAMS(); phase_final(p); }
#undef RUN
#undef KPARAMS
#undef XN
#undef MOD
}
constexpr int N_PHASES = 2 + 2 * 7 + 2 * 8 + 1;


extern "C" void kernel_launch(void* const* d_in, const int* in_sizes, int n_in, void* d_out, int out_size, void* d_ws, size_t ws_size, hipStream_t stream) {
  static int grid = 0;
  if (grid == 0) {
    if (n_in != 29 || ws_size < WS_END) { fprintf(stderr, "kernel_launch: n_in %d ws %zu (need 29, >= %zu)\n", n_in, ws_size, (size_t)WS_END); grid = -1; return; }
    int dev = 0, cus = 0, per_cu = 0;
    hipGetDevice(&dev);
    hipDeviceGetAttribute(&cus, hipDeviceAttributeMultiprocessorCount, dev);
    if (hipFuncSetAttribute((const void*)mega, hipFuncAttributeMaxDynamicSharedMemorySize, LDS_BYTES) != hipSuccess) { fprintf(stderr, "kernel_launch: hipFuncSetAttribute failed\n"); grid = -1; return; }
    hipOccupancyMaxActiveBlocksPerMultiprocessor(&per_cu, (const void*)mega, 512, LDS_BYTES);
    if (per_cu < 1) { fprintf(stderr, "kernel_launch: occupancy query says %d blocks per CU\n", per_cu); per_cu = 1; }
    grid = cus * per_cu;
  }
  if (grid < 0) return;
  Params p{};
  for (int i = 0; i < 29; ++i) p.in[i] = (const float*)d_in[i];
  p.out = (float*)d_out; p.ws = (unsigned char*)d_ws;

  if (hipMemsetAsync(d_ws, 0, 16384, stream) != hipSuccess) { fprintf(stderr, "kernel_launch: memset of the barrier words failed\n"); return; }
  void* args[] = {&p};
  hipError_t e = hipLaunchCooperativeKernel((const void*)mega, dim3(grid), dim3(512), args, LDS_BYTES, stream);
  if (e != hipSuccess) fprintf(stderr, "cooperative launch failed: %s (grid %d)\n", hipGetErrorString(e), grid);

}
```

Baseline: 1.499 ms.

## Fuse QKV post-processing into GEMM epilogue and batch norm/modulate phases

The separate qkv post-processing phase is removed and replaced by a GEMM epilogue that does per-head RMS norm, rotary, and scatter of q/k/v into their buffers and outputs, which drops one grid barrier and one round trip through memory. The norm/modulate and final-norm phases now handle 4 rows per wave with interleaved reductions, and gamma/shift/scale are staged in LDS. Other changes: a hardware bf16 pack instruction, vectorized cache conversion, the host memset of barrier words replaced by in-kernel zeroing followed by a grid.sync, and forced inlining of helpers. The in-kernel barrier reset adds ordering risk, and the fused epilogue adds register pressure to the QKV GEMM.

```diff
diff --git a/kernel.hip b/kernel.hip
--- a/kernel.hip
+++ b/kernel.hip
@@ -24,7 +24,7 @@
 constexpr size_t WS_QKV = WS_R, WS_Q = WS_R + 24 * MiB, WS_KP = WS_R + 40 * MiB, WS_VP = WS_R + 42 * MiB, WS_O = WS_R + 44 * MiB;
 constexpr size_t WS_H = WS_R;
 constexpr size_t WS_KS = WS_R + 96 * MiB, WS_VS = WS_R + 102 * MiB, WS_FRG = WS_R + 108 * MiB, WS_END = WS_R + 130 * MiB;
-constexpr size_t FRG_J = 11 * MiB / 2, FRG_L1 = (size_t)1024 * (4 * 256 + 40);
+constexpr size_t FRG_J = 11 * MiB / 2, FRG_L1 = (size_t)1024 * (4 * 256 + 34);
 constexpr size_t FILT_J = 10 * MiB / 4;
 constexpr size_t FILT_L1 = 1024 * 512;
 
@@ -42,7 +42,7 @@
 
 __device__ __forceinline__ bf16_t f2bf(float f) { unsigned u = __float_as_uint(f); u += 0x7FFFu + ((u >> 16) & 1u); return (bf16_t)(u >> 16); }
 __device__ __forceinline__ float bf2f(bf16_t b) { return __uint_as_float(((unsigned)b) << 16); }
-__device__ __forceinline__ unsigned pack2(float lo, float hi) { return (unsigned)f2bf(lo) | ((unsigned)f2bf(hi) << 16); }
+__device__ __forceinline__ unsigned pack2(float lo, float hi) { unsigned r; asm("v_cvt_pk_bf16_f32 %0, %1, %2" : "=v"(r) : "v"(lo), "v"(hi)); return r; }
 __device__ __forceinline__ float wave_sum(float v) {
 #pragma unroll
   for (int o = 32; o >= 1; o >>= 1) v += __shfl_xor(v, o);
@@ -53,6 +53,8 @@
   for (int o = 32; o >= 1; o >>= 1) v = fmaxf(v, __shfl_xor(v, o));
   return v;
 }
+__device__ __forceinline__ unsigned bidx() { unsigned b; asm volatile("s_mov_b32 %0, %1" : "=s"(b) : "s"(__builtin_amdgcn_workgroup_id_x())); return b; }
+__device__ __forceinline__ unsigned gdim() { unsigned g = __builtin_amdgcn_grid_size_x() / __builtin_amdgcn_workgroup_size_x(); asm volatile("" : "+s"(g)); return g; }
 __device__ __forceinline__ int tidx() { int t = threadIdx.x; asm volatile("" : "+v"(t)); return t; }
 __device__ __forceinline__ int cond_of(int m) { return m < NPR ? 4 : ((m - NPR) >> 10); }
 __device__ __forceinline__ float silu_f(float x) { return x / (1.f + expf(-x)); }
@@ -100,7 +102,7 @@
   bf16_t* o = cur.dst + (size_t)row * cur.K + cur.k0 + kc;
   *(u32x4*)o = w0; *(u32x4*)(o + 8) = w1;
 }
-__device__ void cvt_all(KP p, float* lds_f, int late, int start, int count, int stride) {
+__device__ __forceinline__ void cvt_all(KP p, float* lds_f, int late, int start, int count, int stride) {
   const int tid = tidx();
   float* tileA = lds_f; float* tileB = lds_f + 64 * 129 + 64;
   if (count <= 0) return;
@@ -129,7 +131,7 @@
 }
 
 constexpr int NT_MOD = 4 * 3 * 16;
-__device__ void task_mod(KP p, int t, float* sl  , float* modp) {
+__device__ __forceinline__ void task_mod(KP p, int t, float* sl  , float* modp) {
   const int tid = tidx();
   const int l = t / 48, rem = t % 48, cb = rem / 16, kc = rem % 16;
   __syncthreads();
@@ -153,7 +155,7 @@
 
 constexpr int NT_FILT = 320;
 constexpr int FL_H1 = 0, FL_H2 = 4160, FL_W1 = 8320, FL_W2 = FL_W1 + 2112, FL_W3 = FL_W2 + 4096, FL_END = FL_W3 + 16384;
-__device__ void task_filt(KP p, int t, float* fl) {
+__device__ __forceinline__ void task_filt(KP p, int t, float* fl) {
   const int tid = tidx(), lane = tid & 63, wid = __builtin_amdgcn_readfirstlane(tid >> 6);
   const int combo = t >> 3, nchunk = t & 7;
   const int j = combo / 20, r = combo % 20;
@@ -220,9 +222,9 @@
     const float delta = fabsf(MIN_DECAY + (MAX_DECAY - MIN_DECAY) * ((float)c / 1023.f));
     float val = acc[q] * __expf(-tn * delta);
     if (isb && tpos == 0) val = 0.f;
-    bf16_t* rec = (bf16_t*)(p->ws + WS_FRG) + (size_t)j * FRG_J + (lsel ? FRG_L1 : 0) + (size_t)c * (4 * L + 40);
+    bf16_t* rec = (bf16_t*)(p->ws + WS_FRG) + (size_t)j * FRG_J + (lsel ? FRG_L1 : 0) + (size_t)c * (4 * L + 34);
     if (isb && tpos == 0) rec[0] = 0;
-    else { const int i = isb ? (L + tpos) : (L - tpos); const bf16_t bv = f2bf(val); rec[i] = bv; rec[2 * L + 40 + i - 1] = bv; }
+    else { const int i = isb ? (L + tpos) : (L - tpos); const bf16_t bv = f2bf(val); rec[i] = bv; rec[2 * L + 34 + i - 1] = bv; }
     acc[q] = val * val;
   }
   __syncthreads();
@@ -232,9 +234,9 @@
   if (tid < 256) { float s = 0.f; for (int k = 0; k < 64; ++k) s += h1[tid * 65 + ((k + tid) & 63)]; fsq[nchunk * 256 + tid] = s; }
 }
 
-__device__ void phase_p0(KP p, unsigned char* lds) {
+__device__ __forceinline__ void phase_p0(KP p, unsigned char* lds) {
   float* fl = (float*)lds;
-  const int G = gridDim.x, b = blockIdx.x, tid = tidx();
+  const int G = gdim(), b = bidx(), tid = tidx();
   for (int t = b; t < NT_FILT + NT_MOD / 2; t += G) {
     __syncthreads();
     if (t < NT_FILT) task_filt(p, t, fl);
@@ -243,17 +245,22 @@
   cvt_all(p, fl, 0, b, (NT_CVT_HALF - b + G - 1) / G, G);
   {
     bf16_t* KS = (bf16_t*)(p->ws + WS_KS); bf16_t* VS = (bf16_t*)(p->ws + WS_VS);
-    const int n = 4 * 2 * 512 * 256;
-    for (int i = b * 512 + tid; i < n; i += G * 512) {
+    const int n8 = 4 * 2 * 512 * 256 / 8;
+    for (int i8 = b * 512 + tid; i8 < n8; i8 += G * 512) {
+      const int i = i8 * 8;
       const int e = i & 255, pos = (i >> 8) & 511, j = (i >> 17) & 1, bb = i >> 18;
       const size_t o = ((size_t)(j * 4 + bb) * 1536 + 1024 + pos) * 256 + e;
-      KS[o] = f2bf(p->in[I_CK][i]); VS[o] = f2bf(p->in[I_CV][i]);
-    }
-  }
-}
-
-__device__ void mod_finalize(KP p, int late, const float* MP) {
-  const int G = gridDim.x, b = blockIdx.x, tid = tidx();
+      const f32x4 k0 = *(const f32x4*)(p->in[I_CK] + i), k1 = *(const f32x4*)(p->in[I_CK] + i + 4), v0 = *(const f32x4*)(p->in[I_CV] + i), v1 = *(const f32x4*)(p->in[I_CV] + i + 4);
+      u32x4 kw, vw;
+      kw.x = pack2(k0[0], k0[1]); kw.y = pack2(k0[2], k0[3]); kw.z = pack2(k1[0], k1[1]); kw.w = pack2(k1[2], k1[3]);
+      vw.x = pack2(v0[0], v0[1]); vw.y = pack2(v0[2], v0[3]); vw.z = pack2(v1[0], v1[1]); vw.w = pack2(v1[2], v1[3]);
+      *(u32x4*)(KS + o) = kw; *(u32x4*)(VS + o) = vw;
+    }
+  }
+}
+
+__device__ __forceinline__ void mod_finalize(KP p, int late, const float* MP) {
+  const int G = gdim(), b = bidx(), tid = tidx();
   float* MOD = (float*)(p->ws + WS_MOD);
   for (int i = late * (2 * 5 * 6144) + b * 512 + tid; i < (late + 1) * (2 * 5 * 6144); i += G * 512) {
     const int n = i % 6144, l = i / (5 * 6144);
@@ -263,87 +270,122 @@
     MOD[i] = s;
   }
 }
-__device__ void phase_p0b(KP p) {
-  const int G = gridDim.x, b = blockIdx.x, tid = tidx();
+__device__ __forceinline__ void phase_p0b(KP p) {
+  const int G = gdim(), b = bidx(), tid = tidx();
   mod_finalize(p, 0, (const float*)(p->ws + WS_ZT));
   float* RN = (float*)(p->ws + WS_RNORM); const float* FS = (const float*)(p->ws + WS_FSQP);
-  for (int i = b * 512 + tid; i < 4096; i += G * 512) {
+  for (int i = b + tid * G; i < 4096; i += G * 512) {
     const int c = i & 1023, jl = i >> 10, nch = (jl & 1) ? 16 : 4;
     float s = 0.f;
-    for (int ch = 0; ch < nch; ++ch) s += FS[((size_t)jl * 16 + ch) * 2048 + c] + FS[((size_t)jl * 16 + ch) * 2048 + 1024 + c];
+#pragma unroll
+    for (int ch = 0; ch < 16; ++ch) if (ch < nch) s += FS[((size_t)jl * 16 + ch) * 2048 + c] + FS[((size_t)jl * 16 + ch) * 2048 + 1024 + c];
     RN[i] = 1.f / sqrtf(s + EPS);
   }
 }
 
-__device__ void phase_nm(KP p, int layer, int which, bool addp) {
-  const int lane = tidx() & 63, wid = tidx() >> 6;
+typedef float f32x2v __attribute__((ext_vector_type(2)));
+__device__ __forceinline__ void phase_nm(KP p, int layer, int which, bool addp, unsigned char* lds_) {
+  const int tid = tidx(), lane = tid & 63, wid = __builtin_amdgcn_readfirstlane(tid >> 6);
   float* Y = (float*)(p->ws + WS_Y); const bf16_t* P1 = (const bf16_t*)(p->ws + WS_P1); bf16_t* XN = (bf16_t*)(p->ws + WS_XN);
   const float* g = p->in[which ? I_NFFN : I_NMIX] + layer * D;
-  const int stride = gridDim.x * 8;
-  for (int ma = blockIdx.x * 8 + wid; ma < MTOK; ma += 2 * stride) {
-    const int mb = ma + stride; const bool hb = mb < MTOK;
-    f32x4 v[2][4]; uint2 pa[2][4], pb[2][4];
-#pragma unroll
-    for (int r = 0; r < 2; ++r) {
-      const int m = r == 0 ? ma : (hb ? mb : ma);
+  __attribute__((address_space(3))) float* ml = (__attribute__((address_space(3))) float*)lds_;
+  for (int mb = bidx() * 32; mb < MTOK; mb += gdim() * 32) {
+    const float* mod = (const float*)(p->ws + WS_MOD) + (size_t)(layer * 5 + cond_of(mb)) * 6144 + which * 3072;
+    { const int k = tid * 2;
+      *(__attribute__((address_space(3))) f32x2v*)(ml + k) = *(const f32x2v*)(g + k);
+      *(__attribute__((address_space(3))) f32x2v*)(ml + 1024 + k) = *(const f32x2v*)(mod + k);
+      *(__attribute__((address_space(3))) f32x2v*)(ml + 2048 + k) = *(const f32x2v*)(mod + 1024 + k); }
+    const int m0 = mb + wid * 4;
+    f32x4 v[4][4]; uint2 pa[4][4], pb[4][4];
+#pragma unroll
+    for (int r = 0; r < 4; ++r) {
+      const int m = m0 + r;
       const float* src = layer == 0 ? (m < NPR ? p->in[I_XP] + (size_t)m * D : p->in[I_XS] + (size_t)(m - NPR) * D) : Y + (size_t)m * D;
 #pragma unroll
       for (int i = 0; i < 4; ++i) { v[r][i] = *(const f32x4*)(src + i * 256 + lane * 4);
         if (addp) { pa[r][i] = *(const uint2*)(P1 + (size_t)m * D + i * 256 + lane * 4); pb[r][i] = *(const uint2*)(P1 + P1_HALF + (size_t)m * D + i * 256 + lane * 4); } }
     }
-#pragma unroll
-    for (int r = 0; r < 2; ++r) if (r == 0 || hb) {
-      const int m = r == 0 ? ma : mb;
-      float ss = 0.f;
+    __syncthreads();
+    float ss[4];
+#pragma unroll
+    for (int r = 0; r < 4; ++r) {
+      const int m = m0 + r;
+      ss[r] = 0.f;
 #pragma unroll
       for (int i = 0; i < 4; ++i) {
         if (addp) {
           v[r][i][0] += __uint_as_float(pa[r][i].x << 16) + __uint_as_float(pb[r][i].x << 16); v[r][i][1] += __uint_as_float(pa[r][i].x & 0xFFFF0000u) + __uint_as_float(pb[r][i].x & 0xFFFF0000u);
           v[r][i][2] += __uint_as_float(pa[r][i].y << 16) + __uint_as_float(pb[r][i].y << 16); v[r][i][3] += __uint_as_float(pa[r][i].y & 0xFFFF0000u) + __uint_as_float(pb[r][i].y & 0xFFFF0000u);
           *(f32x4*)(Y + (size_t)m * D + i * 256 + lane * 4) = v[r][i]; }
-        ss += v[r][i][0] * v[r][i][0] + v[r][i][1] * v[r][i][1] + v[r][i][2] * v[r][i][2] + v[r][i][3] * v[r][i][3]; }
-      ss = wave_sum(ss);
-      const float rs = rsqrtf(ss * (1.f / D) + EPS);
-      const float* mod = (const float*)(p->ws + WS_MOD) + (size_t)(layer * 5 + cond_of(m)) * 6144 + which * 3072;
-#pragma unroll
-      for (int i = 0; i < 4; ++i) {
-        const int k = i * 256 + lane * 4;
-        const f32x4 gg = *(const f32x4*)(g + k), sh = *(const f32x4*)(mod + k), sc = *(const f32x4*)(mod + 1024 + k);
-        float o[4];
-#pragma unroll
-        for (int e = 0; e < 4; ++e) o[e] = (v[r][i][e] * rs * gg[e]) * (1.f + sc[e]) + sh[e];
-        uint2 w; w.x = pack2(o[0], o[1]); w.y = pack2(o[2], o[3]);
-        *(uint2*)(XN + (size_t)m * D + k) = w;
-      }
-    }
-  }
-}
-
-__device__ void phase_final(KP p) {
-  const int lane = tidx() & 63, wid = tidx() >> 6;
-  const float* Y = (const float*)(p->ws + WS_Y);
-  const float* g = p->in[I_FN];
-  for (int m = blockIdx.x * 8 + wid; m < MTOK; m += gridDim.x * 8) {
-    const float* y = Y + (size_t)m * D;
-    f32x4 v[4]; float ss = 0.f;
-#pragma unroll
-    for (int i = 0; i < 4; ++i) { v[i] = *(const f32x4*)(y + i * 256 + lane * 4);
-      { const bf16_t* P1 = (const bf16_t*)(p->ws + WS_P1); const uint2 pa = *(const uint2*)(P1 + (size_t)m * D + i * 256 + lane * 4), pb = *(const uint2*)(P1 + P1_HALF + (size_t)m * D + i * 256 + lane * 4);
-        v[i][0] += __uint_as_float(pa.x << 16) + __uint_as_float(pb.x << 16); v[i][1] += __uint_as_float(pa.x & 0xFFFF0000u) + __uint_as_float(pb.x & 0xFFFF0000u);
-        v[i][2] += __uint_as_float(pa.y << 16) + __uint_as_float(pb.y << 16); v[i][3] += __uint_as_float(pa.y & 0xFFFF0000u) + __uint_as_float(pb.y & 0xFFFF0000u); }
-      ss += v[i][0] * v[i][0] + v[i][1] * v[i][1] + v[i][2] * v[i][2] + v[i][3] * v[i][3]; }
-    ss = wave_sum(ss);
-    const float r = rsqrtf(ss * (1.f / D) + EPS);
+        ss[r] += v[r][i][0] * v[r][i][0] + v[r][i][1] * v[r][i][1] + v[r][i][2] * v[r][i][2] + v[r][i][3] * v[r][i][3]; }
+    }
+#pragma unroll
+    for (int o = 32; o >= 1; o >>= 1) {
+#pragma unroll
+      for (int r = 0; r < 4; ++r) ss[r] += __shfl_xor(ss[r], o);
+    }
+    float rs[4];
+#pragma unroll
+    for (int r = 0; r < 4; ++r) rs[r] = rsqrtf(ss[r] * (1.f / D) + EPS);
 #pragma unroll
     for (int i = 0; i < 4; ++i) {
       const int k = i * 256 + lane * 4;
-      const f32x4 gg = *(const f32x4*)(g + k);
-      f32x4 o; o[0] = v[i][0] * r * gg[0]; o[1] = v[i][1] * r * gg[1]; o[2] = v[i][2] * r * gg[2]; o[3] = v[i][3] * r * gg[3];
-      *(f32x4*)(p->out + (size_t)m * D + k) = o;
-    }
-  }
-}
-
+      const f32x4 gg = *(const __attribute__((address_space(3))) f32x4*)(ml + k), sh = *(const __attribute__((address_space(3))) f32x4*)(ml + 1024 + k), sc = *(const __attribute__((address_space(3))) f32x4*)(ml + 2048 + k);
+#pragma unroll
+      for (int r = 0; r < 4; ++r) {
+        float o[4];
+#pragma unroll
+        for (int e = 0; e < 4; ++e) o[e] = (v[r][i][e] * rs[r] * gg[e]) * (1.f + sc[e]) + sh[e];
+        uint2 w; w.x = pack2(o[0], o[1]); w.y = pack2(o[2], o[3]);
+        *(uint2*)(XN + (size_t)(m0 + r) * D + k) = w;
+      }
+    }
+    if (mb + (int)gdim() * 32 < MTOK) __syncthreads();
+  }
+}
+
+__device__ __forceinline__ void phase_final(KP p) {
+  const int tid_ = tidx(), lane = tid_ & 63, wid = __builtin_amdgcn_readfirstlane(tid_ >> 6);
+  const float* Y = (const float*)(p->ws + WS_Y); const bf16_t* P1 = (const bf16_t*)(p->ws + WS_P1);
+  const float* g = p->in[I_FN];
+  constexpr int NR = 4;
+  for (int m0 = (bidx() * 8 + wid) * NR; m0 < MTOK; m0 += gdim() * 8 * NR) {
+    f32x4 v[NR][4]; uint2 pa[NR][4], pb[NR][4]; f32x4 gg[4];
+#pragma unroll
+    for (int r = 0; r < NR; ++r) {
+      const int m = m0 + r;
+#pragma unroll
+      for (int i = 0; i < 4; ++i) { v[r][i] = *(const f32x4*)(Y + (size_t)m * D + i * 256 + lane * 4);
+        pa[r][i] = *(const uint2*)(P1 + (size_t)m * D + i * 256 + lane * 4); pb[r][i] = *(const uint2*)(P1 + P1_HALF + (size_t)m * D + i * 256 + lane * 4); }
+    }
+#pragma unroll
+    for (int i = 0; i < 4; ++i) gg[i] = *(const f32x4*)(g + i * 256 + lane * 4);
+    float ss[NR];
+#pragma unroll
+    for (int r = 0; r < NR; ++r) {
+      ss[r] = 0.f;
+#pragma unroll
+      for (int i = 0; i < 4; ++i) {
+        v[r][i][0] += __uint_as_float(pa[r][i].x << 16) + __uint_as_float(pb[r][i].x << 16); v[r][i][1] += __uint_as_float(pa[r][i].x & 0xFFFF0000u) + __uint_as_float(pb[r][i].x & 0xFFFF0000u);
+        v[r][i][2] += __uint_as_float(pa[r][i].y << 16) + __uint_as_float(pb[r][i].y << 16); v[r][i][3] += __uint_as_float(pa[r][i].y & 0xFFFF0000u) + __uint_as_float(pb[r][i].y & 0xFFFF0000u);
+        ss[r] += v[r][i][0] * v[r][i][0] + v[r][i][1] * v[r][i][1] + v[r][i][2] * v[r][i][2] + v[r][i][3] * v[r][i][3]; }
+    }
+#pragma unroll
+    for (int o = 32; o >= 1; o >>= 1) {
+#pragma unroll
+      for (int r = 0; r < NR; ++r) ss[r] += __shfl_xor(ss[r], o);
+    }
+#pragma unroll
+    for (int r = 0; r < NR; ++r) {
+      const float rs = rsqrtf(ss[r] * (1.f / D) + EPS);
+#pragma unroll
+      for (int i = 0; i < 4; ++i) {
+        f32x4 o; o[0] = v[r][i][0] * rs * gg[i][0]; o[1] = v[r][i][1] * rs * gg[i][1]; o[2] = v[r][i][2] * rs * gg[i][2]; o[3] = v[r][i][3] * rs * gg[i][3];
+        *(f32x4*)(p->out + (size_t)(m0 + r) * D + i * 256 + lane * 4) = o;
+      }
+    }
+  }
+}
 
 namespace pg8 {
 #define PG8_LAS __attribute__((address_space(3)))
@@ -399,18 +441,94 @@
                 *(u32x4*)(H + (size_t)(row0 + ai * HALF + m * 16) * DFF + col0) = w; }
     }
 };
+struct EpiQkv {
+    static constexpr bool PERM = true, AFTER_DRAIN = false;
+    KP p; PG8_LAS float* xl; int j;
+    __device__ __forceinline__ void operator()(const f32x4 (&acc)[2][2][4][2], const Unit& u, int wr, int wc, int fr, int fq) const {
+        bf16_t* const Q = (bf16_t*)(p->ws + WS_Q); bf16_t* const KPr = (bf16_t*)(p->ws + WS_KP); bf16_t* const VP = (bf16_t*)(p->ws + WS_VP);
+        bf16_t* const KS = (bf16_t*)(p->ws + WS_KS) + (size_t)j * 4 * 1536 * 256; bf16_t* const VS = (bf16_t*)(p->ws + WS_VS) + (size_t)j * 4 * 1536 * 256;
+        float* const newk = p->out + (size_t)2 * NPR * D; float* const newv = newk + (size_t)16 * 2 * 256 * 256;
+        const float* const qn = p->in[I_QN] + j * 128; const float* const kn = p->in[I_KN] + j * 128;
+        const int pn = u.pn, pm = u.pm, dbase = wc * 32 + 8 * fq;
+        const bool isq = pn < 4, isv = pn == 5, smp = pm >= 16;
+        if (!isv) {
+#pragma unroll
+            for (int ai = 0; ai < 2; ++ai)
+#pragma unroll
+                for (int m = 0; m < 4; ++m)
+#pragma unroll
+                    for (int bj = 0; bj < 2; ++bj) {
+                        const f32x4 a = acc[ai][bj][m][0], b = acc[ai][bj][m][1];
+                        float sq = (a[0] * a[0] + a[1] * a[1]) + (a[2] * a[2] + a[3] * a[3]) + (b[0] * b[0] + b[1] * b[1]) + (b[2] * b[2] + b[3] * b[3]);
+                        sq += __shfl_xor(sq, 16); sq += __shfl_xor(sq, 32);
+                        if (fq == 0) xl[(((((wr * 2 + ai) * 4 + m) * 16 + fr) * 2 + bj) << 2) + wc] = sq;
+                    }
+            asm volatile("s_waitcnt lgkmcnt(0)" ::: "memory"); __builtin_amdgcn_s_barrier(); asm volatile("" ::: "memory");
+        }
+        const float* gn = isq ? qn : kn;
+        f32x4 g0 = {1.f, 1.f, 1.f, 1.f}, g1 = g0;
+        if (!isv) { g0 = *(const f32x4*)(gn + dbase); g1 = *(const f32x4*)(gn + dbase + 4); }
+#pragma unroll
+        for (int ai = 0; ai < 2; ++ai)
+#pragma unroll
+            for (int m = 0; m < 4; ++m) {
+                const int row = pm * BM + ai * HALF + wr * 64 + m * 16 + fr;
+                float cs[4], sn[4];
+                if (smp && !isv) {
+                    const int t = (row - NPR) & 1023; const float pos = (float)(wc < 2 ? (t >> 6) : (t & 63));
+#pragma unroll
+                    for (int k = 0; k < 4; ++k) { const float rev = pos * (__builtin_amdgcn_exp2f(-(float)(((dbase >> 1) + k) & 31) * 0.41524101186092029f) * INV_2PI); cs[k] = cos_rev(rev); sn[k] = sin_rev(rev); }
+                }
+#pragma unroll
+                for (int bj = 0; bj < 2; ++bj) {
+                    f32x4 v0 = acc[ai][bj][m][0], v1 = acc[ai][bj][m][1];
+                    if (!isv) {
+                        const f32x4 q4 = *(const PG8_LAS f32x4*)(xl + (((((wr * 2 + ai) * 4 + m) * 16 + fr) * 2 + bj) << 2));
+                        const float r = rsqrtf(((q4[0] + q4[1]) + (q4[2] + q4[3])) * (1.f / 128.f) + EPS);
+                        v0 = v0 * r * g0; v1 = v1 * r * g1;
+                        if (smp) {
+                            f32x4 w0, w1;
+                            w0[0] = v0[0] * cs[0] - v0[1] * sn[0]; w0[1] = v0[0] * sn[0] + v0[1] * cs[0]; w0[2] = v0[2] * cs[1] - v0[3] * sn[1]; w0[3] = v0[2] * sn[1] + v0[3] * cs[1];
+                            w1[0] = v1[0] * cs[2] - v1[1] * sn[2]; w1[1] = v1[0] * sn[2] + v1[1] * cs[2]; w1[2] = v1[2] * cs[3] - v1[3] * sn[3]; w1[3] = v1[2] * sn[3] + v1[3] * cs[3];
+                            v0 = w0; v1 = w1;
+                        }
+                    }
+                    u32x4 w; w.x = cvt_pk_bf16(v0[0], v0[1]); w.y = cvt_pk_bf16(v0[2], v0[3]); w.z = cvt_pk_bf16(v1[0], v1[1]); w.w = cvt_pk_bf16(v1[2], v1[3]);
+                    if (isq) *(u32x4*)(Q + (size_t)row * D + pn * BM + bj * HALF + dbase) = w;
+                    else if (!smp) {
+                        *(u32x4*)((isv ? VP : KPr) + (size_t)row * 256 + bj * HALF + dbase) = w;
+                        float* o = (isv ? newv : newk) + ((((size_t)(row >> 8) * 2 + j) * 256 + (row & 255)) * 2 + bj) * 128 + dbase;
+                        *(f32x4*)o = v0; *(f32x4*)(o + 4) = v1;
+                    } else {
+                        const int b = (row - NPR) >> 10, t = (row - NPR) & 1023;
+                        *(u32x4*)((isv ? VS : KS) + ((size_t)b * 1536 + t) * 256 + bj * HALF + dbase) = w;
+                    }
+                }
+            }
+        if (!isv) { asm volatile("s_waitcnt lgkmcnt(0)" ::: "memory"); __builtin_amdgcn_s_barrier(); asm volatile("" ::: "memory"); }
+    }
+};
 struct EpiGate {
     static constexpr bool PERM = true, AFTER_DRAIN = false;
-    bf16_t* P; const float* gate;
+    bf16_t* P; const float* gate; const PG8_LAS float* lg;
     __device__ __forceinline__ void operator()(const f32x4 (&acc)[2][2][4][2], const Unit& u, int wr, int wc, int fr, int fq) const {
         const int row0 = u.pm * BM + wr * 64 + fr, col0 = u.pn * BM + wc * 32 + 8 * fq;
         bf16_t* const dstb = P + (size_t)u.ks * P1_HALF;
+        f32x4 gv[2][2];
+        if (lg) {
+#pragma unroll
+            for (int bj = 0; bj < 2; ++bj) { gv[bj][0] = *(const PG8_LAS f32x4*)(lg + wc * 32 + 8 * fq + bj * HALF); gv[bj][1] = *(const PG8_LAS f32x4*)(lg + wc * 32 + 8 * fq + bj * HALF + 4); }
+        } else {
+            const float* gp = gate + cond_of(u.pm * BM) * 6144 + col0;
+#pragma unroll
+            for (int bj = 0; bj < 2; ++bj) { gv[bj][0] = *(const f32x4*)(gp + bj * HALF); gv[bj][1] = *(const f32x4*)(gp + bj * HALF + 4); }
+        }
 #pragma unroll
         for (int ai = 0; ai < 2; ++ai)
 #pragma unroll
-            for (int m = 0; m < 4; ++m) { const int row = row0 + ai * HALF + m * 16; const float* gp = gate + cond_of(row) * 6144 + col0; bf16_t* rowp = dstb + (size_t)row * D + col0;
-#pragma unroll
-                for (int bj = 0; bj < 2; ++bj) { const f32x4 v0 = acc[ai][bj][m][0] * *(const f32x4*)(gp + bj * HALF), v1 = acc[ai][bj][m][1] * *(const f32x4*)(gp + bj * HALF + 4);
+            for (int m = 0; m < 4; ++m) { const int row = row0 + ai * HALF + m * 16; bf16_t* rowp = dstb + (size_t)row * D + col0;
+#pragma unroll
+                for (int bj = 0; bj < 2; ++bj) { const f32x4 v0 = acc[ai][bj][m][0] * gv[bj][0], v1 = acc[ai][bj][m][1] * gv[bj][1];
                     u32x4 w; w.x = cvt_pk_bf16(v0[0], v0[1]); w.y = cvt_pk_bf16(v0[2], v0[3]); w.z = cvt_pk_bf16(v1[0], v1[1]); w.w = cvt_pk_bf16(v1[2], v1[3]);
                     *(u32x4*)(rowp + bj * HALF) = w; } }
     }
@@ -536,13 +654,25 @@
 }
 }
 
+__device__ __forceinline__ void gemm_run(unsigned char* lds, const bf16_t* A, const bf16_t* Bt, int M, int N, int Ktot, int KS, const pg8::EpiGate& E0) {
+    pg8::StaticOrder S; S.init(M, N, KS, (int)gdim(), (int)bidx());
+    pg8::Gemm g; g.A = A; g.Bt = Bt; g.M = M; g.N = N; g.K = Ktot / KS; g.ld = Ktot;
+    pg8::EpiGate E = E0;
+    pg8::Unit u0;
+    if (S.nwg <= (int)gdim() && S.next(0, u0)) {
+        PG8_LAS float* lg = (PG8_LAS float*)((PG8_LAS unsigned char*)lds + pg8::STAGE_BYTES);
+        const int tid = tidx();
+        if (tid < 64) *(PG8_LAS f32x4*)(lg + tid * 4) = *(const f32x4*)(E0.gate + cond_of(u0.pm * pg8::BM) * 6144 + u0.pn * pg8::BM + tid * 4);
+        E.lg = lg;
+    }
+    __syncthreads();
+    pg8::gemm_phase<pg8::EpiGate, pg8::StaticOrder, true, true>((PG8_LAS unsigned char*)lds, g, S, E);
+}
 template <class Epi>
 __device__ __forceinline__ void gemm_run(unsigned char* lds, const bf16_t* A, const bf16_t* Bt, int M, int N, int Ktot, int KS, const Epi& E) {
-    pg8::StaticOrder S; S.init(M, N, KS, (int)gridDim.x, (int)blockIdx.x);
+    pg8::StaticOrder S; S.init(M, N, KS, (int)gdim(), (int)bidx());
     pg8::Gemm g; g.A = A; g.Bt = Bt; g.M = M; g.N = N; g.K = Ktot / KS; g.ld = Ktot;
-    __syncthreads();
     pg8::gemm_phase<Epi, pg8::StaticOrder, true, true>((PG8_LAS unsigned char*)lds, g, S, E);
-    __syncthreads();
 }
 
 
@@ -551,9 +681,9 @@
 struct LcUnit { int lsel, L, P, REC, c0, m0; };
 __device__ __forceinline__ LcUnit lc_unit(int q) {
   LcUnit u; u.lsel = q < 512 ? 1 : 0; const int qq = q & 511; u.c0 = (qq >> 2) * 8; u.m0 = ((u.lsel ? 4 : 0) + (qq & 3)) * 1024;
-  u.L = u.lsel ? 1024 : 256; u.P = u.L >> 5; u.REC = 4 * u.L + 40; return u;
-}
-__device__ void phase_lc(KP p, int j, unsigned char* lds_) {
+  u.L = u.lsel ? 1024 : 256; u.P = u.L >> 5; u.REC = 4 * u.L + 34; return u;
+}
+__device__ __forceinline__ void phase_lc(KP p, int j, unsigned char* lds_) {
   LDSP unsigned char* lds = (LDSP unsigned char*)lds_;
   const int tid = tidx(), lane = tid & 63, wid = tid >> 6, n = lane & 31, hi = lane >> 5;
   const bf16_t* ZT = (const bf16_t*)(p->ws + WS_ZT); bf16_t* YG = (bf16_t*)(p->ws + WS_YG);
@@ -566,13 +696,12 @@
       const bool first_ = (tok0_ & ((U).L - 1)) == 0, last_ = ((tok0_ + 8) & ((U).L - 1)) == 0; \
       _Pragma("unroll") for (int part_ = 0; part_ < 3; ++part_) { const bf16_t* z_ = ZT + (size_t)(part_ * 1024 + (U).c0 + ch_) * MTOK + (U).m0 + tok0_; \
         zr[tk_][part_] = *(const u32x4*)z_; zh[tk_][part_][0] = first_ ? 0.f : bf2f(z_[-1]); zh[tk_][part_][1] = last_ ? 0.f : bf2f(z_[8]); } } } while (0)
-  int q = blockIdx.x;
+  int q = bidx();
   if (q >= 1024) return;
   LcUnit cur = lc_unit(q);
   LC_PREFETCH(cur);
   for (;;) {
     const int L = cur.L, P = cur.P, REC = cur.REC, c0 = cur.c0, lsel = cur.lsel; const size_t m0 = (size_t)cur.m0;
-    __syncthreads();
     {
       LDSP u32x4* dst = (LDSP u32x4*)(lds + LC_FR);
 #pragma unroll
@@ -603,15 +732,16 @@
     }
     if (tid < 4) ((LDSP unsigned*)(lds + LC_Z))[tid] = 0u;
     __syncthreads();
-    const int qn = q + gridDim.x; const bool has = qn < 1024;
+    const int qn = q + gdim(); const bool has = qn < 1024;
     LcUnit nxt = cur;
     if (has) { nxt = lc_unit(qn); LC_PREFETCH(nxt); }
+    const float rn = ((const float*)(p->ws + WS_RNORM))[(j * 2 + lsel) * 1024 + c0 + wid], bs = p->in[I_HBIAS][j * D + c0 + wid];
     f32x16 acc;
 #pragma unroll
     for (int r = 0; r < 16; ++r) acc[r] = 0.f;
     {
       const int par = n & 1;
-      LDSP const unsigned char* fa = lds + LC_FR + wid * (REC * 2) + (par ? (2 * L + 40) * 2 : 0) + 2 * (L - n - par + 8 * hi);
+      LDSP const unsigned char* fa = lds + LC_FR + wid * (REC * 2) + (par ? (2 * L + 34) * 2 : 0) + 2 * (L - n - par + 8 * hi);
       LDSP const unsigned char* ub = lds + LC_U + wid * 2560 + (40 * n + 8 * hi) * 2;
       const int ti = n & (P - 1);
 #define LC_LOAD(s_, AW, BF) do { const int dl_ = ((s_) >> 1) - (P - 1), ks_ = (s_) & 1; \
@@ -620,18 +750,18 @@
         LDSP const unsigned char* bp_ = ((unsigned)(ti - dl_) < (unsigned)P) ? (ub + (-40 * dl_ + 16 * ks_) * 2) : (lds + LC_Z); \
         BF = *(LDSP const volatile bf16x8*)bp_; } while (0)
       const int nsteps = 2 * (2 * P - 1);
-      u32x4 a0, a1; bf16x8 b0, b1;
-      LC_LOAD(0, a0, b0);
-      for (int s2 = 0; s2 < nsteps; s2 += 2) {
-        LC_LOAD(s2 + 1, a1, b1);
-        acc = __builtin_amdgcn_mfma_f32_32x32x16_bf16(__builtin_bit_cast(bf16x8, a0), b0, acc, 0, 0, 0);
-        if (s2 + 2 < nsteps) LC_LOAD(s2 + 2, a0, b0);
-        acc = __builtin_amdgcn_mfma_f32_32x32x16_bf16(__builtin_bit_cast(bf16x8, a1), b1, acc, 0, 0, 0);
+      u32x4 a0, a1, a2, a3, a4, a5; bf16x8 b0, b1, b2, b3, b4, b5;
+      LC_LOAD(0, a0, b0); LC_LOAD(1, a1, b1); LC_LOAD(2, a2, b2); LC_LOAD(3, a3, b3); LC_LOAD(4, a4, b4);
+#define LC_STEP(k_, AC, BC, AN, BN) do { if (s6 + (k_) + 5 < nsteps) LC_LOAD(s6 + (k_) + 5, AN, BN); \
+        acc = __builtin_amdgcn_mfma_f32_32x32x16_bf16(__builtin_bit_cast(bf16x8, AC), BC, acc, 0, 0, 0); } while (0)
+      for (int s6 = 0; s6 < nsteps; s6 += 6) {
+        LC_STEP(0, a0, b0, a5, b5); LC_STEP(1, a1, b1, a0, b0); LC_STEP(2, a2, b2, a1, b1);
+        LC_STEP(3, a3, b3, a2, b2); LC_STEP(4, a4, b4, a3, b3); LC_STEP(5, a5, b5, a4, b4);
       }
+#undef LC_STEP
 #undef LC_LOAD
     }
     {
-      const float rn = ((const float*)(p->ws + WS_RNORM))[(j * 2 + lsel) * 1024 + c0 + wid], bs = p->in[I_HBIAS][j * D + c0 + wid];
       LDSP const bf16_t* uu = (LDSP const bf16_t*)(lds + LC_U) + wid * 1280 + 40 * n;
       LDSP const bf16_t* xx = (LDSP const bf16_t*)(lds + LC_X0) + wid * 1280 + 40 * n;
       LDSP bf16_t* so = (LDSP bf16_t*)(lds + LC_S) + wid * 1088 + 34 * n;
@@ -654,50 +784,7 @@
     cur = nxt; q = qn;
   }
 #undef LC_PREFETCH
-  __syncthreads();
-}
-
-__device__ void phase_qkvpost(KP p, int j) {
-  const int lane = tidx() & 63, wid = tidx() >> 6;
-  const unsigned* QKV = (const unsigned*)(p->ws + WS_QKV);
-  unsigned* Q = (unsigned*)(p->ws + WS_Q); unsigned* KP = (unsigned*)(p->ws + WS_KP); unsigned* VP = (unsigned*)(p->ws + WS_VP);
-  unsigned* KS = (unsigned*)(p->ws + WS_KS) + (size_t)j * 4 * 1536 * 128; unsigned* VS = (unsigned*)(p->ws + WS_VS) + (size_t)j * 4 * 1536 * 128;
-  const float* qn = p->in[I_QN] + j * 128; const float* kn = p->in[I_KN] + j * 128;
-  float* newk = p->out + (size_t)2 * NPR * D; float* newv = newk + (size_t)16 * 2 * 256 * 256;
-  const float qg0 = qn[2 * lane], qg1 = qn[2 * lane + 1], kg0 = kn[2 * lane], kg1 = kn[2 * lane + 1];
-  const float freq = exp2f(-(float)(lane & 31) * 0.41524101186092029f);
-  for (int m = blockIdx.x * 8 + wid; m < MTOK; m += gridDim.x * 8) {
-    const bool smp = m >= NPR;
-    float cs = 1.f, sn = 0.f;
-    if (smp) { const int t = (m - NPR) & 1023; const float pos = (float)(lane < 32 ? (t >> 6) : (t & 63)); const float rev = (pos * freq) * INV_2PI; cs = cos_rev(rev); sn = sin_rev(rev); }
-#pragma unroll
-    for (int s = 0; s < 12; ++s) {
-      const unsigned raw = QKV[(size_t)m * 768 + s * 64 + lane];
-      float x0 = __uint_as_float(raw << 16), x1 = __uint_as_float(raw & 0xFFFF0000u);
-      if (s < 10) {
-        const float ss = wave_sum(x0 * x0 + x1 * x1);
-        const float r = rsqrtf(ss * (1.f / 128.f) + EPS);
-        x0 = x0 * r * (s < 8 ? qg0 : kg0); x1 = x1 * r * (s < 8 ? qg1 : kg1);
-        if (smp) { const float a = x0, b = x1; x0 = a * cs - b * sn; x1 = a * sn + b * cs; }
-      }
-      const unsigned w = pack2(x0, x1);
-      if (s < 8) Q[(size_t)m * 512 + s * 64 + lane] = w;
-      else {
-        const int kv = (s - 8) & 1; const bool isk = s < 10;
-        if (!smp) {
-          (isk ? KP : VP)[(size_t)m * 128 + kv * 64 + lane] = w;
-          const int b = m >> 8, t = m & 255;
-          float* o = (isk ? newk : newv) + ((((size_t)b * 2 + j) * 256 + t) * 2 + kv) * 128 + 2 * lane;
-          o[0] = x0; o[1] = x1;
-        } else {
-          const int b = (m - NPR) >> 10, t = (m - NPR) & 1023;
-          (isk ? KS : VS)[((size_t)b * 1536 + t) * 128 + kv * 64 + lane] = w;
-        }
-      }
-    }
-  }
-}
-
+}
 
 namespace att {
 typedef unsigned short bf16;
@@ -844,11 +931,11 @@
 }
 }
 
-__device__ void phase_att(KP p, int j, unsigned char* lds) {
+__device__ __forceinline__ void phase_att(KP p, int j, unsigned char* lds) {
   const bf16_t* Q = (const bf16_t*)(p->ws + WS_Q); bf16_t* O = (bf16_t*)(p->ws + WS_O);
   const bf16_t* KP = (const bf16_t*)(p->ws + WS_KP); const bf16_t* VP = (const bf16_t*)(p->ws + WS_VP);
   const bf16_t* KS = (const bf16_t*)(p->ws + WS_KS) + (size_t)j * 4 * 1536 * 256; const bf16_t* VS = (const bf16_t*)(p->ws + WS_VS) + (size_t)j * 4 * 1536 * 256;
-  for (int u = blockIdx.x; u < 256; u += gridDim.x) {
+  for (int u = bidx(); u < 256; u += gdim()) {
     __syncthreads();
     if (u < 128) {
       const int qb = u & 3, h = (u >> 2) & 7, b = u >> 5, kv = h >> 2;
@@ -862,14 +949,18 @@
   }
   __syncthreads();
   if (j == 0) {
-    for (int w = (int)((blockIdx.x + gridDim.x - (128 % gridDim.x)) % gridDim.x); w < 128; w += gridDim.x)
+    for (int w = (int)((bidx() + gdim() - (128 % gdim())) % gdim()); w < 128; w += gdim())
       cvt_all(p, (float*)lds, 1, w * 23, 23, 1);
     __syncthreads();
   }
 }
 
-__device__ void qkv_idle_work(KP p, unsigned char* lds) {
-  const int G = (int)gridDim.x, b = (int)blockIdx.x, first = G > 192 ? 192 : 0, nw = G - first;
+__device__ __forceinline__ pg8::EpiQkv make_epi_qkv(KP p, int j, unsigned char* lds) {
+  pg8::EpiQkv e; e.p = p; e.xl = (PG8_LAS float*)((PG8_LAS unsigned char*)lds + pg8::STAGE_BYTES); e.j = j;
+  return e;
+}
+__device__ __forceinline__ void qkv_idle_work(KP p, unsigned char* lds) {
+  const int G = (int)gdim(), b = (int)bidx(), first = G > 192 ? 192 : 0, nw = G - first;
   if (b >= first) for (int t = b - first; t < 96; t += nw) task_mod(p, 96 + t, (float*)lds, (float*)(p->ws + WS_FILT));
   __syncthreads();
 }
@@ -901,7 +992,7 @@
     return b;
 }
 __device__ __forceinline__ void xcd_barrier_complete(unsigned* bar, unsigned x, unsigned& nloc, unsigned& nx) {
-    const unsigned G = gridDim.x * gridDim.y * gridDim.z;
+    const unsigned G = gdim() * gridDim.y * gridDim.z;
     unsigned sum, cnt, mine, sp = 0u;
     for (;;) {
         sum = 0u; cnt = 0u; mine = 0u;
@@ -949,32 +1040,32 @@
   volatile LAS unsigned* xst = (volatile LAS unsigned*)((LAS unsigned char*)lds + (LDS_BYTES - 16));
   if (threadIdx.x < 4) xst[threadIdx.x] = 0u;
   __syncthreads();
-  (void)xcd_barrier_post((unsigned*)((KP)__builtin_amdgcn_kernarg_segment_ptr())->ws, xst);
+  if (bidx() == 0) { unsigned* bw = (unsigned*)((KP)__builtin_amdgcn_kernarg_segment_ptr())->ws; for (int i = threadIdx.x; i < 4096; i += 512) bw[i] = 0u; }
 #define XN ((bf16_t*)(p->ws + WS_XN))
 #define MOD ((const float*)(p->ws + WS_MOD))
 #define XBAR() do { XcdBarrier b_; b_.bar = (unsigned*)KPARAMS()->ws; b_.x = xb_xcc_id(); b_.st = xst; xcd_barrier(b_); } while (0)
 #define KPARAMS() ({ unsigned long long a_ = (unsigned long long)__builtin_amdgcn_kernarg_segment_ptr(); asm volatile("" : "+s"(a_)); (KP)a_; })
 #define RUN(stmt) do { int lv = l; asm volatile("" : "+s"(lv)); const int jv = lv >> 1; (void)jv; const KP p = KPARAMS(); stmt; XBAR(); } while (0)
-  { const KP p = KPARAMS(); phase_p0(p, lds); if (p->ph_lo != 0) grid.sync(); }
-  XBAR();
+  { const KP p = KPARAMS(); phase_p0(p, lds); }
+  grid.sync();
+  (void)xcd_barrier_post((unsigned*)((KP)__builtin_amdgcn_kernarg_segment_ptr())->ws, xst);
   { const KP p = KPARAMS(); phase_p0b(p); }
   XBAR();
 #pragma unroll 1
   for (int l = 0; l < 4; ++l) {
-    RUN(phase_nm(p, lv, 0, lv > 0));
+    RUN(phase_nm(p, lv, 0, lv > 0, lds));
     if ((l & 1) == 0) {
       RUN(gemm_run(lds, (const bf16_t*)(p->ws + WS_WIN) + (size_t)jv * 3072 * D, XN, 3072, MTOK, D, 1, pg8::EpiBf16{(bf16_t*)(p->ws + WS_ZT), MTOK}));
       RUN(phase_lc(p, jv, lds));
-      RUN(gemm_run(lds, (const bf16_t*)(p->ws + WS_YG), (const bf16_t*)(p->ws + WS_WHO) + (size_t)jv * D * D, MTOK, D, D, 2, pg8::EpiGate{(bf16_t*)(p->ws + WS_P1), MOD + (size_t)lv * 5 * 6144 + 2048}));
+      RUN(gemm_run(lds, (const bf16_t*)(p->ws + WS_YG), (const bf16_t*)(p->ws + WS_WHO) + (size_t)jv * D * D, MTOK, D, D, 2, pg8::EpiGate{(bf16_t*)(p->ws + WS_P1), MOD + (size_t)lv * 5 * 6144 + 2048, nullptr}));
     } else {
-      RUN({ gemm_run(lds, XN, (const bf16_t*)(p->ws + WS_WQKV) + (size_t)jv * QKVD * D, MTOK, QKVD, D, 1, pg8::EpiBf16{(bf16_t*)(p->ws + WS_QKV), QKVD}); if (lv == 1) qkv_idle_work(p, lds); });
-      RUN(phase_qkvpost(p, jv));
+      RUN({ gemm_run(lds, XN, (const bf16_t*)(p->ws + WS_WQKV) + (size_t)jv * QKVD * D, MTOK, QKVD, D, 1, make_epi_qkv(p, jv, lds)); if (lv == 1) qkv_idle_work(p, lds); });
       RUN(phase_att(p, jv, lds));
-      RUN(gemm_run(lds, (const bf16_t*)(p->ws + WS_O), (const bf16_t*)(p->ws + WS_WAO) + (size_t)jv * D * D, MTOK, D, D, 2, pg8::EpiGate{(bf16_t*)(p->ws + WS_P1), MOD + (size_t)lv * 5 * 6144 + 2048}));
-    }
-    RUN({ phase_nm(p, lv, 1, true); if (lv == 1) mod_finalize(p, 1, (const float*)(p->ws + WS_FILT)); });
+      RUN(gemm_run(lds, (const bf16_t*)(p->ws + WS_O), (const bf16_t*)(p->ws + WS_WAO) + (size_t)jv * D * D, MTOK, D, D, 2, pg8::EpiGate{(bf16_t*)(p->ws + WS_P1), MOD + (size_t)lv * 5 * 6144 + 2048, nullptr}));
+    }
+    RUN({ phase_nm(p, lv, 1, true, lds); if (lv == 1) mod_finalize(p, 1, (const float*)(p->ws + WS_FILT)); });
     RUN(gemm_run(lds, XN, (const bf16_t*)(p->ws + WS_WGU) + (size_t)lv * 2 * DFF * D, MTOK, 2 * DFF, D, 1, pg8::EpiSwiglu{(bf16_t*)(p->ws + WS_H)}));
-    RUN(gemm_run(lds, (const bf16_t*)(p->ws + WS_H), (const bf16_t*)(p->ws + WS_WDN) + (size_t)lv * D * DFF, MTOK, D, DFF, 2, pg8::EpiGate{(bf16_t*)(p->ws + WS_P1), MOD + (size_t)lv * 5 * 6144 + 5 * 1024}));
+    RUN(gemm_run(lds, (const bf16_t*)(p->ws + WS_H), (const bf16_t*)(p->ws + WS_WDN) + (size_t)lv * D * DFF, MTOK, D, DFF, 2, pg8::EpiGate{(bf16_t*)(p->ws + WS_P1), MOD + (size_t)lv * 5 * 6144 + 5 * 1024, nullptr}));
   }
   { const KP p = KPARAMS(); phase_final(p); }
 #undef RUN
@@ -1002,7 +1093,6 @@
   for (int i = 0; i < 29; ++i) p.in[i] = (const float*)d_in[i];
   p.out = (float*)d_out; p.ws = (unsigned char*)d_ws;
 
-  if (hipMemsetAsync(d_ws, 0, 16384, stream) != hipSuccess) { fprintf(stderr, "kernel_launch: memset of the barrier words failed\n"); return; }
   void* args[] = {&p};
   hipError_t e = hipLaunchCooperativeKernel((const void*)mega, dim3(grid), dim3(512), args, LDS_BYTES, stream);
   if (e != hipSuccess) fprintf(stderr, "cooperative launch failed: %s (grid %d)\n", hipGetErrorString(e), grid);
```

New measurement: 1.381 ms. 7.9% less time.
